# Kernel tuning notes

Measured on AMD Instinct MI355X. Metric: run time of the kernel, lower is better.

Reference implementation:

```python
"""Hybrid decoder trunk: 2 layers, causal.

Even layers: one combined input projection feeding two parallel head groups,
  A = chunked causal gMLP spatial gating (4 channel groups x 128, chunks of 128)
  B = dilated sliding-window attention, LongNet mixture of (window, dilation)
      = (128,1),(512,4),(2048,16), ALiBi penalty, denominator-weighted merge
  outputs concatenated, multiplied by a SiLU gate path, one output projection.
Odd layers: RWKV-7 time mixing (data-dependent decay, vector-valued state
  update), with a Mamba-style SiLU gate before its output projection.
Pre-RMSNorm, plain residual adds, final RMSNorm.

Input  x: (BATCH, SEQ, D_MODEL) float32
Output  : (BATCH, SEQ, D_MODEL)
"""
import math
import jax, jax.numpy as jnp
from jax import lax
import numpy as np

D_MODEL = 1024
BATCH = 2
SEQ = 16384
DEPTH = 2

MIX_WIDTH = D_MODEL
GM_GROUPS = 4
GM_CH = MIX_WIDTH // 2 // GM_GROUPS
GM_CHUNK = 128
GM_WIDTH = GM_GROUPS * GM_CH
ATT_HEADS = 8
ATT_HD = MIX_WIDTH // 2 // ATT_HEADS
ATT_WIDTH = ATT_HEADS * ATT_HD
DILATED_PATTERNS = ((128, 1), (512, 4), (2048, 16))
ATT_BLOCK = 128
DIL_PAD = ATT_BLOCK * 16
IN_EVEN = 2 * GM_WIDTH + 3 * ATT_WIDTH + MIX_WIDTH
RW_HEAD = 64
RW_HEADS = D_MODEL // RW_HEAD
RW_DECAY_LORA = 64
RW_AAA_LORA = 64
RMS_EPS = 1e-6
LNX_EPS = 64e-5
N_EVEN = (DEPTH + 1) // 2
N_ODD = DEPTH // 2


def rmsnorm(x, g):
    xf = x.astype(jnp.float32)
    y = xf * lax.rsqrt(jnp.mean(xf * xf, axis=-1, keepdims=True) + RMS_EPS)
    return (y * g.astype(jnp.float32)).astype(x.dtype)


def alibi_slopes(n_heads):
    s = 2.0 ** (-8.0 * np.arange(1, n_heads + 1) / n_heads)
    return jnp.asarray(s, dtype=jnp.float32)


def dilated_window_attention(q, k, v, window, dilation):
    """q,k,v: (B, S_pad, H, hd). Each query t attends to t - j*dilation, j=0..window/dilation.
    Keys are gathered by stride via a (L, dilation) reshape, then banded 128-blocks.
    Returns normalised output (B,S_pad,H,hd), row max and denominator (B,S_pad,H)."""
    B, S, H, hd = q.shape
    L = S // dilation
    nblk = L // ATT_BLOCK
    reach = window // dilation

    def blocks(t):
        return t.reshape(B, nblk, ATT_BLOCK, dilation, H, hd)

    def with_prev(t):
        prev = jnp.concatenate([jnp.zeros_like(t[:, :1]), t[:, :-1]], axis=1)
        return jnp.concatenate([prev, t], axis=2)

    qb = blocks(q)
    kc = with_prev(blocks(k))
    vc = with_prev(blocks(v))
    s = jnp.einsum('bnqrhc,bnkrhc->bnrhqk', qb, kc).astype(jnp.float32) / math.sqrt(hd)

    qi = jnp.arange(ATT_BLOCK)[:, None]
    kloc = jnp.arange(2 * ATT_BLOCK)[None, :] - ATT_BLOCK
    j = qi - kloc
    blk = jnp.arange(nblk)[:, None, None]
    valid = (j >= 0) & (j <= reach) & (blk * ATT_BLOCK + kloc[None] >= 0)
    bias = -alibi_slopes(H)[:, None, None] * (j * dilation).astype(jnp.float32)
    s = jnp.where(valid[None, :, None, None], s + bias[None, None, None], -jnp.inf)
    m = jnp.max(s, axis=-1, keepdims=True)
    p = jnp.exp(s - m)
    l = jnp.sum(p, axis=-1)
    o = jnp.einsum('bnrhqk,bnkrhc->bnqrhc', p, vc.astype(jnp.float32))
    l_t = l.transpose(0, 1, 4, 2, 3)
    o = (o / l_t[..., None]).reshape(B, S, H, hd)
    m_t = m[..., 0].transpose(0, 1, 4, 2, 3).reshape(B, S, H)
    return o, m_t, l_t.reshape(B, S, H)


def mixed_dilated_attention(q, k, v):
    """q,k,v: (B, S, H, hd). Causal LongNet mixture, combined by softmax denominators."""
    B, S, H, hd = q.shape
    s_pad = -(-S // DIL_PAD) * DIL_PAD
    pad = ((0, 0), (0, s_pad - S), (0, 0), (0, 0))
    qp, kp, vp = jnp.pad(q, pad), jnp.pad(k, pad), jnp.pad(v, pad)
    outs = [dilated_window_attention(qp, kp, vp, w, d) for (w, d) in DILATED_PATTERNS]
    m_all = jnp.stack([o[1] for o in outs], axis=0)
    l_all = jnp.stack([o[2] for o in outs], axis=0)
    o_all = jnp.stack([o[0] for o in outs], axis=0)
    wts = l_all * jnp.exp(m_all - jnp.max(m_all, axis=0, keepdims=True))
    out = jnp.sum(wts[..., None] * o_all, axis=0) / jnp.sum(wts, axis=0)[..., None]
    return out[:, :S].astype(q.dtype)


def even_mixer(h, w_in, gm_norm, gm_ws, gm_b, w_out):
    """Parallel head groups A (chunked gMLP) and B (dilated attention). h: (B,S,D)."""
    B, S, _ = h.shape
    proj = h @ w_in
    splits = list(np.cumsum([GM_WIDTH, GM_WIDTH, ATT_WIDTH, ATT_WIDTH, ATT_WIDTH]))
    u, va, q, k, vb, z = jnp.split(proj, splits, axis=-1)
    u = jax.nn.gelu(u)
    va = rmsnorm(jax.nn.gelu(va).reshape(B, S, GM_GROUPS, GM_CH), gm_norm)
    vch = va.reshape(B, S // GM_CHUNK, GM_CHUNK, GM_GROUPS, GM_CH)
    ws = gm_ws * jnp.tril(jnp.ones((GM_CHUNK, GM_CHUNK), dtype=gm_ws.dtype))[None]
    spatial = jnp.einsum('gts,bnsgc->bntgc', ws, vch) + gm_b.T[:, :, None]
    a_out = u * spatial.reshape(B, S, GM_WIDTH)
    heads = lambda t: t.reshape(B, S, ATT_HEADS, ATT_HD)
    b_out = mixed_dilated_attention(heads(q), heads(k), heads(vb)).reshape(B, S, ATT_WIDTH)
    y = jnp.concatenate([a_out, b_out], axis=-1) * jax.nn.silu(z)
    return y @ w_out


def rwkv7_scan(r, w, k, v, kk, a):
    """All inputs (S, B, H, N) float32. State (B, H, N_v, N_k)."""
    _, B, H, N = r.shape

    def step(state, inp):
        r_t, w_t, k_t, v_t, kk_t, a_t = inp
        sa = jnp.einsum('bhvk,bhk->bhv', state, -kk_t)
        state = (state * w_t[:, :, None, :]
                 + sa[..., None] * (kk_t * a_t)[:, :, None, :]
                 + v_t[..., None] * k_t[:, :, None, :])
        y_t = jnp.einsum('bhvk,bhk->bhv', state, r_t)
        return state, y_t

    state0 = jnp.zeros((B, H, N, N), dtype=jnp.float32)
    _, ys = lax.scan(step, state0, (r, w, k, v, kk, a))
    return ys


def odd_mixer(h, mu, w_r, w_k, w_v, w_g, w0, w1, w2, a0, a1, a2, k_k, k_a, r_k, lnx_w, lnx_b, w_o):
    """RWKV-7 time mixing with SiLU gate path. h: (B,S,D)."""
    B, S, D = h.shape
    f32 = jnp.float32
    xx = jnp.concatenate([jnp.zeros_like(h[:, :1]), h[:, :-1]], axis=1) - h
    xr, xw, xk, xv, xa, xg = [h + xx * mu[i] for i in range(6)]
    r = xr @ w_r
    k = xk @ w_k
    v = xv @ w_v
    g = xg @ w_g
    logw = -jax.nn.softplus(-(w0 + jnp.tanh(xw @ w1) @ w2).astype(f32)) - 0.5
    decay = jnp.exp(-jnp.exp(logw))
    a = jax.nn.sigmoid((a0 + (xa @ a1) @ a2).astype(f32))
    hs = lambda t: t.astype(f32).reshape(B, S, RW_HEADS, RW_HEAD)
    kk = hs(k * k_k)
    kk = kk * lax.rsqrt(jnp.maximum(jnp.sum(kk * kk, axis=-1, keepdims=True), 1e-24))
    k = k.astype(f32) * (1.0 + (a - 1.0) * k_a.astype(f32))
    rh, kh, vh, wh, ah = hs(r), hs(k), hs(v), hs(decay), hs(a)
    tm = lambda t: t.transpose(1, 0, 2, 3)
    ys = rwkv7_scan(tm(rh), tm(wh), tm(kh), tm(vh), tm(kk), tm(ah)).transpose(1, 0, 2, 3)
    mean = jnp.mean(ys, axis=-1, keepdims=True)
    var = jnp.mean((ys - mean) ** 2, axis=-1, keepdims=True)
    y = ((ys - mean) * lax.rsqrt(var + LNX_EPS)).reshape(B, S, D) * lnx_w.astype(f32) + lnx_b.astype(f32)
    bonus = jnp.sum(rh * kh * r_k.astype(f32), axis=-1, keepdims=True) * vh
    y = (y + bonus.reshape(B, S, D)).astype(h.dtype) * jax.nn.silu(g)
    return y @ w_o


def setup_inputs(seed: int = 0) -> dict:
    key = jax.random.key(seed)
    ks = iter(jax.random.split(key, 40))
    nrm = lambda shape, scale: scale * jax.random.normal(next(ks), shape, dtype=jnp.float32)
    D, Ne, No, H, N = D_MODEL, N_EVEN, N_ODD, RW_HEADS, RW_HEAD
    return {
        "x": nrm((BATCH, SEQ, D), 1.0),
        "ln_even": 1.0 + nrm((Ne, D), 0.02),
        "w_in_even": nrm((Ne, D, IN_EVEN), D ** -0.5),
        "gm_norm": 1.0 + nrm((Ne, GM_GROUPS, GM_CH), 0.02),
        "gm_ws": nrm((Ne, GM_GROUPS, GM_CHUNK, GM_CHUNK), 0.5 * GM_CHUNK ** -0.5),
        "gm_b": 1.0 + nrm((Ne, GM_GROUPS, GM_CHUNK), 0.1),
        "w_out_even": nrm((Ne, MIX_WIDTH, D), 0.5 * MIX_WIDTH ** -0.5),
        "ln_odd": 1.0 + nrm((No, D), 0.02),
        "rw_mu": jax.random.uniform(next(ks), (No, 6, D), dtype=jnp.float32),
        "rw_wr": nrm((No, D, D), D ** -0.5),
        "rw_wk": nrm((No, D, D), D ** -0.5),
        "rw_wv": nrm((No, D, D), D ** -0.5),
        "rw_wg": nrm((No, D, D), D ** -0.5),
        "rw_w0": jax.random.uniform(next(ks), (No, D), dtype=jnp.float32, minval=-5.0, maxval=1.0),
        "rw_w1": nrm((No, D, RW_DECAY_LORA), D ** -0.5),
        "rw_w2": nrm((No, RW_DECAY_LORA, D), 0.1 * RW_DECAY_LORA ** -0.5),
        "rw_a0": nrm((No, D), 0.1),
        "rw_a1": nrm((No, D, RW_AAA_LORA), D ** -0.5),
        "rw_a2": nrm((No, RW_AAA_LORA, D), 0.1 * RW_AAA_LORA ** -0.5),
        "rw_kk": 0.85 + nrm((No, D), 0.02),
        "rw_ka": 1.0 + nrm((No, D), 0.02),
        "rw_rk": nrm((No, H, N), 0.1),
        "rw_lnw": 1.0 + nrm((No, D), 0.02),
        "rw_lnb": nrm((No, D), 0.01),
        "rw_wo": nrm((No, D, D), 0.5 * D ** -0.5),
        "final_norm": 1.0 + nrm((D,), 0.02),
    }


def reference(x, ln_even, w_in_even, gm_norm, gm_ws, gm_b, w_out_even,
              ln_odd, rw_mu, rw_wr, rw_wk, rw_wv, rw_wg, rw_w0, rw_w1, rw_w2,
              rw_a0, rw_a1, rw_a2, rw_kk, rw_ka, rw_rk, rw_lnw, rw_lnb, rw_wo,
              final_norm):
    for layer in range(DEPTH):
        i = layer // 2
        if layer % 2 == 0:
            h = rmsnorm(x, ln_even[i])
            x = x + even_mixer(h, w_in_even[i], gm_norm[i], gm_ws[i], gm_b[i], w_out_even[i])
        else:
            h = rmsnorm(x, ln_odd[i])
            x = x + odd_mixer(h, rw_mu[i], rw_wr[i], rw_wk[i], rw_wv[i], rw_wg[i],
                              rw_w0[i], rw_w1[i], rw_w2[i], rw_a0[i], rw_a1[i], rw_a2[i],
                              rw_kk[i], rw_ka[i], rw_rk[i], rw_lnw[i], rw_lnb[i], rw_wo[i])
    return rmsnorm(x, final_norm)
```

## Files before the change

### kernel.hip

```cpp
#include <hip/hip_runtime.h>
#include <hip/hip_cooperative_groups.h>
#include <stdint.h>
#include <cstdio>
namespace cg = cooperative_groups;

#ifndef MEGA
#define MEGA 1
#endif

typedef unsigned short bfu;
using bf16x8 = __attribute__((ext_vector_type(8))) short;
using f32x4 = __attribute__((ext_vector_type(4))) float;
#define DEVI __device__ __forceinline__

constexpr int GSTAGE_BYTES = 2 * 128 * 72 * 2;
constexpr int T_TOK = 32768;
constexpr int SEQ = 16384;
constexpr int SMEM_BYTES = 2 * GSTAGE_BYTES + 4096 + 512;

struct Params {
  const float *x, *ln_even, *w_in, *gm_norm, *gm_ws, *gm_b, *w_out, *ln_odd, *mu, *wr, *wk, *wv, *wg, *w0, *w1, *w2,
      *a0, *a1, *a2, *k_k, *k_a, *r_k, *lnw, *lnb, *wo, *fnorm;
  float* out;
  bfu *WT_in, *WT_out, *WT_3, *WT_o, *W2T, *A2T;
  bfu *H, *U, *GVT, *Q, *K, *VT, *SZ, *Y, *R, *K1, *V1, *SG, *EW, *AA, *YS, *TW, *TA, *GT, *MRT;
  float *G15, *COEF;
};

DEVI float bf2f(unsigned b) { return __uint_as_float(b << 16); }
DEVI unsigned f2bf(float x) {
  const __bf16 h = (__bf16)x;
  return (unsigned)__builtin_bit_cast(unsigned short, h);
}
typedef __bf16 bf16x2_t __attribute__((ext_vector_type(2)));
typedef float float2_t __attribute__((ext_vector_type(2)));
DEVI unsigned pkbf(float a, float b) {
  const float2_t f = {a, b};
  const bf16x2_t h = __builtin_convertvector(f, bf16x2_t);
  return __builtin_bit_cast(unsigned, h);
}
DEVI void unpack8(uint4 v, float* f) {
  f[0] = __uint_as_float(v.x << 16); f[1] = __uint_as_float(v.x & 0xffff0000u);
  f[2] = __uint_as_float(v.y << 16); f[3] = __uint_as_float(v.y & 0xffff0000u);
  f[4] = __uint_as_float(v.z << 16); f[5] = __uint_as_float(v.z & 0xffff0000u);
  f[6] = __uint_as_float(v.w << 16); f[7] = __uint_as_float(v.w & 0xffff0000u);
}
DEVI uint4 pack8(const float* f) {
  uint4 r;
  r.x = pkbf(f[0], f[1]);
  r.y = pkbf(f[2], f[3]);
  r.z = pkbf(f[4], f[5]);
  r.w = pkbf(f[6], f[7]);
  return r;
}
DEVI float sigmoid_(float x) { return 1.f / (1.f + __expf(-x)); }
DEVI float silu_(float x) { return x * sigmoid_(x); }
DEVI float tanh_(float y) { float t = __expf(2.f * y); return 1.f - 2.f / (1.f + t); }
DEVI float gelu_(float x) {
  float y = 0.7978845608028654f * (x + 0.044715f * x * x * x);
  return 0.5f * x * (1.f + tanh_(y));
}
DEVI float wave_sum(float v) {
#pragma unroll
  for (int o = 32; o > 0; o >>= 1) v += __shfl_xor(v, o);
  return v;
}
DEVI float wave_max(float v) {
#pragma unroll
  for (int o = 32; o > 0; o >>= 1) v = fmaxf(v, __shfl_xor(v, o));
  return v;
}
template <int CTRL>
DEVI float dppf(float x) {
  return __int_as_float(__builtin_amdgcn_update_dpp(0, __float_as_int(x), CTRL, 0xF, 0xF, true));
}
DEVI float reduce16(float x) {
  x += dppf<0xB1>(x);
  x += dppf<0x4E>(x);
  x += dppf<0x141>(x);
  x += dppf<0x140>(x);
  return x;
}

constexpr int LROW = 72;
constexpr int GSTAGE = 2 * 128 * LROW;

template <int DIST = 2, class ALoad, class Epi>
DEVI void gemm_tile(char* smem, const ALoad& aload, const bfu* __restrict__ Bt, int ldb, int K, int m0, int n0,
                    const Epi& epi) {
  bfu* sbase = (bfu*)smem;
  const int tid = threadIdx.x, lane = tid & 63, wid = tid >> 6, wr = wid >> 1, wc = wid & 1;
  const int fr = lane & 15, fq = lane >> 4;
  f32x4 acc[4][4];
#pragma unroll
  for (int i = 0; i < 4; ++i)
#pragma unroll
    for (int j = 0; j < 4; ++j) acc[i][j] = f32x4{0.f, 0.f, 0.f, 0.f};
  const int r0 = tid >> 3, kc = (tid & 7) * 8;
  const int nk = K >> 6;
  struct GRegs { typename ALoad::Raw a0, a1, a2, a3; uint4 b0, b1, b2, b3; };
  GRegs g0, g1;
  const bfu* Bp = Bt + (size_t)(n0 + r0) * ldb + kc;
  const size_t ldb32 = (size_t)ldb * 32;
#define GEMM_ISSUE(R, KT)                                   \
  {                                                         \
    const int k0_ = ((KT) << 6);                            \
    R.a0 = aload.load(m0 + r0, k0_ + kc);                   \
    R.a1 = aload.load(m0 + r0 + 32, k0_ + kc);              \
    R.a2 = aload.load(m0 + r0 + 64, k0_ + kc);              \
    R.a3 = aload.load(m0 + r0 + 96, k0_ + kc);              \
    R.b0 = *(const uint4*)(Bp + k0_);                       \
    R.b1 = *(const uint4*)(Bp + ldb32 + k0_);               \
    R.b2 = *(const uint4*)(Bp + 2 * ldb32 + k0_);           \
    R.b3 = *(const uint4*)(Bp + 3 * ldb32 + k0_);           \
  }
#define GEMM_COMMIT(R, S, KT)                               \
  {                                                         \
    const int k1_ = ((KT) << 6) + kc;                       \
    bfu* A_ = sbase + (S) * GSTAGE + r0 * LROW + kc;        \
    bfu* B_ = A_ + 128 * LROW;                              \
    *(uint4*)(A_) = aload.finish(R.a0, m0 + r0, k1_);                   \
    \
    *(uint4*)(A_ + 32 * LROW) = aload.finish(R.a1, m0 + r0 + 32, k1_);  \
    \
    *(uint4*)(A_ + 64 * LROW) = aload.finish(R.a2, m0 + r0 + 64, k1_);  \
    \
    *(uint4*)(A_ + 96 * LROW) = aload.finish(R.a3, m0 + r0 + 96, k1_);  \
    \
    *(uint4*)(B_) = R.b0;                                   \
    *(uint4*)(B_ + 32 * LROW) = R.b1;                       \
    *(uint4*)(B_ + 64 * LROW) = R.b2;                       \
    *(uint4*)(B_ + 96 * LROW) = R.b3;                       \
  }
#define GEMM_COMPUTE(S)                                                                          \
  {                                                                                              \
    const bfu* cA = sbase + (S) * GSTAGE;                                                        \
    const bfu* cB = cA + 128 * LROW;                                                             \
    _Pragma("unroll") for (int ks = 0; ks < 2; ++ks) {                                           \
      bf16x8 af[4], bfv[4];                                                                      \
      _Pragma("unroll") for (int i = 0; i < 4; ++i) {                                            \
        af[i] = *(const bf16x8*)(cA + (wr * 64 + i * 16 + fr) * LROW + ks * 32 + fq * 8);        \
        bfv[i] = *(const bf16x8*)(cB + (wc * 64 + i * 16 + fr) * LROW + ks * 32 + fq * 8);       \
      }                                                                                          \
      _Pragma("unroll") for (int i = 0; i < 4; ++i) _Pragma("unroll") for (int j = 0; j < 4; ++j) \
          acc[i][j] = __builtin_amdgcn_mfma_f32_16x16x32_bf16(af[i], bfv[j], acc[i][j], 0, 0, 0); \
    }                                                                                            \
  }
  const int nkm1 = nk - 1;
  if (DIST == 2) {
    GEMM_ISSUE(g0, 0);
    GEMM_ISSUE(g1, (1 < nkm1 ? 1 : nkm1));
    GEMM_COMMIT(g0, 0, 0);
    GEMM_ISSUE(g0, (2 < nkm1 ? 2 : nkm1));
    __syncthreads();
    if (nk == 1) {
      GEMM_COMPUTE(0);
      __syncthreads();
    } else {
      for (int kt = 0; kt < nk; kt += 2) {
        GEMM_COMMIT(g1, 1, (kt + 1 < nkm1 ? kt + 1 : nkm1));
        GEMM_ISSUE(g1, (kt + 3 < nkm1 ? kt + 3 : nkm1));
        GEMM_COMPUTE(0);
        __syncthreads();
        GEMM_COMMIT(g0, 0, (kt + 2 < nkm1 ? kt + 2 : nkm1));
        GEMM_ISSUE(g0, (kt + 4 < nkm1 ? kt + 4 : nkm1));
        GEMM_COMPUTE(1);
        __syncthreads();
      }
    }
  } else {
    GEMM_ISSUE(g0, 0);
    GEMM_COMMIT(g0, 0, 0);
    GEMM_ISSUE(g0, (1 < nkm1 ? 1 : nkm1));
    __syncthreads();
    for (int kt = 0; kt < nk; kt += 2) {
      GEMM_COMMIT(g0, 1, (kt + 1 < nkm1 ? kt + 1 : nkm1));
      GEMM_ISSUE(g0, (kt + 2 < nkm1 ? kt + 2 : nkm1));
      GEMM_COMPUTE(0);
      __syncthreads();
      GEMM_COMMIT(g0, 0, (kt + 2 < nkm1 ? kt + 2 : nkm1));
      GEMM_ISSUE(g0, (kt + 3 < nkm1 ? kt + 3 : nkm1));
      GEMM_COMPUTE(1);
      __syncthreads();
    }
  }
#pragma unroll
  for (int i = 0; i < 4; ++i)
#pragma unroll
    for (int j = 0; j < 4; ++j) epi(m0 + wr * 64 + i * 16 + fq * 4, n0 + wc * 64 + j * 16 + fr, acc[i][j]);
}

struct TileSched {
  int bid, nb, MT, NT, SM, SN, j, snc;
  bool swz;
  DEVI TileSched(int bid_, int nb_, int MT_, int NT_, int SM_, int SN_)
      : bid(bid_), nb(nb_), MT(MT_), NT(NT_), SM(SM_), SN(SN_), j(0) {
    swz = (nb == 8 * SM * SN);
    snc = (NT + SN - 1) / SN;
  }
  DEVI int next(int& mt, int& nt) {
    if (swz) {
      const int xcd = bid & 7, local = bid >> 3;
      const int s = j * 8 + xcd;
      ++j;
      const int sm = s / snc, sn = s - sm * snc;
      if (sm * SM >= MT) return 0;
      mt = sm * SM + local / SN;
      nt = sn * SN + local % SN;
      return (mt < MT && nt < NT) ? 1 : 2;
    } else {
      const int it = bid + j * nb;
      ++j;
      if (it >= MT * NT) return 0;
      mt = it / NT;
      nt = it - mt * NT;
      return 1;
    }
  }
};

struct ALoadPlain {
  typedef uint4 Raw;
  static constexpr bool kFat = false;
  const bfu* A;
  int lda;
  DEVI Raw load(int row, int k) const { return *(const uint4*)(A + (size_t)row * lda + k); }
  DEVI uint4 finish(const Raw& r, int, int) const { return r; }
};

DEVI void transpose_tile(char* smem, const float* __restrict__ src, int Ns, bfu* __restrict__ dst, int ldd, int noff,
                         int k0, int n0) {
  float(*tile)[65] = (float(*)[65])smem;
  const int tid = threadIdx.x;
  const int kr = tid >> 4, nc = (tid & 15) * 4;
#pragma unroll
  for (int p = 0; p < 4; ++p) {
    float4 v = *(const float4*)(src + (size_t)(k0 + kr + 16 * p) * Ns + n0 + nc);
    tile[kr + 16 * p][nc] = v.x;
    tile[kr + 16 * p][nc + 1] = v.y;
    tile[kr + 16 * p][nc + 2] = v.z;
    tile[kr + 16 * p][nc + 3] = v.w;
  }
  __syncthreads();
  const int nr = tid >> 3, kc = (tid & 7) * 8;
#pragma unroll
  for (int p = 0; p < 2; ++p) {
    const int n = nr + 32 * p;
    float f[8];
#pragma unroll
    for (int j = 0; j < 8; ++j) f[j] = tile[kc + j][n];
    *(uint4*)(dst + (size_t)(noff + n0 + n) * ldd + k0 + kc) = pack8(f);
  }
  __syncthreads();
}

DEVI void rms_row_bf16(const float* __restrict__ src, const float* __restrict__ g, bfu* __restrict__ dst, int lane) {
  float4 v[4];
  float ss = 0.f;
#pragma unroll
  for (int i = 0; i < 4; ++i) {
    v[i] = *(const float4*)(src + lane * 4 + 256 * i);
    ss += v[i].x * v[i].x + v[i].y * v[i].y + v[i].z * v[i].z + v[i].w * v[i].w;
  }
  ss = wave_sum(ss);
  const float rinv = rsqrtf(ss * (1.f / 1024.f) + 1e-6f);
#pragma unroll
  for (int i = 0; i < 4; ++i) {
    float4 gg = *(const float4*)(g + lane * 4 + 256 * i);
    uint2 o;
    o.x = pkbf(v[i].x * rinv * gg.x, v[i].y * rinv * gg.y);
    o.y = pkbf(v[i].z * rinv * gg.z, v[i].w * rinv * gg.w);
    *(uint2*)(dst + lane * 4 + 256 * i) = o;
  }
}

DEVI void phase0(const Params& p, char* smem, int bid, int nb) {
  constexpr int NT_IN = 16 * 56, NT_SQ = 256, NT_SM = 16;
  constexpr int c0 = NT_IN, c1 = c0 + NT_SQ, c2 = c1 + 4 * NT_SQ, c3 = c2 + NT_SM, c4 = c3 + NT_SM, c5 = c4 + NT_SQ,
                c6 = c5 + NT_SM, c7 = c6 + NT_SM, c8 = c7 + 2, c9 = c8 + T_TOK / 4;
  for (int it = bid; it < c9; it += nb) {
    if (it < c0) {
      transpose_tile(smem, p.w_in, 3584, p.WT_in, 1024, 0, (it / 56) * 64, (it % 56) * 64);
    } else if (it < c1) {
      int j = it - c0;
      transpose_tile(smem, p.w_out, 1024, p.WT_out, 1024, 0, (j >> 4) * 64, (j & 15) * 64);
    } else if (it < c2) {
      int j = it - c1;
      int w = j >> 8;
      j &= 255;
      const float* src = (w == 0) ? p.wr : (w == 1) ? p.wk : (w == 2) ? p.wv : p.wg;
      transpose_tile(smem, src, 1024, p.WT_3, 1024, w * 1024, (j >> 4) * 64, (j & 15) * 64);
    } else if (it < c3) {
      int j = it - c2;
      transpose_tile(smem, p.w1, 64, p.WT_3, 1024, 4096, j * 64, 0);
    } else if (it < c4) {
      int j = it - c3;
      transpose_tile(smem, p.a1, 64, p.WT_3, 1024, 4224, j * 64, 0);
    } else if (it < c5) {
      int j = it - c4;
      transpose_tile(smem, p.wo, 1024, p.WT_o, 1024, 0, (j >> 4) * 64, (j & 15) * 64);
    } else if (it < c6) {
      int j = it - c5;
      transpose_tile(smem, p.w2, 1024, p.W2T, 64, 0, 0, j * 64);
    } else if (it < c7) {
      int j = it - c6;
      transpose_tile(smem, p.a2, 1024, p.A2T, 64, 0, 0, j * 64);
    } else if (it < c8) {
      int j = it - c7;
      bfu* dst = p.WT_3 + (size_t)(j == 0 ? 4160 : 4288) * 1024;
      for (int e = threadIdx.x; e < 64 * 1024 / 8; e += 256) *(uint4*)(dst + e * 8) = uint4{0, 0, 0, 0};
    } else {
      int row = (it - c8) * 4 + (threadIdx.x >> 6);
      rms_row_bf16(p.x + (size_t)row * 1024, p.ln_even, p.H + (size_t)row * 1024, threadIdx.x & 63);
    }
  }
}

struct Epi1 {
  const Params* p;
  int nt;
  DEVI void operator()(int row, int col, f32x4 v) const {
    if (nt < 4) {
#pragma unroll
      for (int i = 0; i < 4; ++i) p->U[(size_t)(row + i) * 512 + col] = (bfu)f2bf(gelu_(v[i]));
    } else if (nt < 8) {
      const int g = nt - 4, chunk = row >> 7, s = row & 127, c = col & 127;
      uint2 o;
      o.x = pkbf(gelu_(v[0]), gelu_(v[1]));
      o.y = pkbf(gelu_(v[2]), gelu_(v[3]));
      *(uint2*)(p->GVT + ((size_t)((chunk * 4 + g) * 128 + c)) * 128 + s) = o;
    } else if (nt < 12) {
#pragma unroll
      for (int i = 0; i < 4; ++i) p->Q[(size_t)(row + i) * 512 + col - 1024] = (bfu)f2bf(v[i]);
    } else if (nt < 16) {
#pragma unroll
      for (int i = 0; i < 4; ++i) p->K[(size_t)(row + i) * 512 + col - 1536] = (bfu)f2bf(v[i]);
    } else if (nt < 20) {
      const int cc = col - 2048, hh = cc >> 6, dim = cc & 63;
      const int b = row >> 14, s = row & (SEQ - 1);
      bfu* base = p->VT + ((size_t)((b * 8 + hh) * 64 + dim)) * SEQ;
      uint2 o;
      o.x = pkbf(v[0], v[1]);
      o.y = pkbf(v[2], v[3]);
      *(uint2*)(base + s) = o;
      bfu* b1 = base + (size_t)16 * 64 * SEQ;
#pragma unroll
      for (int i = 0; i < 4; ++i) b1[i * (SEQ / 4) + (s >> 2)] = (bfu)f2bf(v[i]);
      bfu* b2 = base + (size_t)2 * 16 * 64 * SEQ;
#pragma unroll
      for (int i = 0; i < 4; ++i) b2[((s + i) & 15) * (SEQ / 16) + (s >> 4)] = (bfu)f2bf(v[i]);
    } else {
#pragma unroll
      for (int i = 0; i < 4; ++i) p->SZ[(size_t)(row + i) * 1024 + col - 2560] = (bfu)f2bf(silu_(v[i]));
    }
  }
};

DEVI void phase1(const Params& p, char* smem, int bid, int nb) {
  constexpr int NT = 28, MT = T_TOK / 128;
  ALoadPlain al{p.H, 1024};
  TileSched ts(bid, nb, MT, NT, 16, 4);
  int mt, nt, st;
  while ((st = ts.next(mt, nt)) != 0) {
    if (st != 1) continue;
    Epi1 epi{&p, nt};
    gemm_tile(smem, al, p.WT_in, 1024, 1024, mt * 128, nt * 128, epi);
  }
}

struct ALoadWs {
  struct Raw { float4 a, b; };
  static constexpr bool kFat = true;
  const float* ws;
  const float* rinv;
  DEVI Raw load(int t, int s0) const {
    Raw r;
    r.a = *(const float4*)(ws + t * 128 + s0);
    r.b = *(const float4*)(ws + t * 128 + s0 + 4);
    return r;
  }
  DEVI uint4 finish(const Raw& r, int t, int s0) const {
    float f[8] = {r.a.x, r.a.y, r.a.z, r.a.w, r.b.x, r.b.y, r.b.z, r.b.w};
#pragma unroll
    for (int j = 0; j < 8; ++j) f[j] = (s0 + j <= t) ? f[j] * rinv[s0 + j] : 0.f;
    return pack8(f);
  }
};
struct EpiGm {
  const Params* p;
  int chunk, g;
  DEVI void operator()(int t, int c, f32x4 v) const {
    const float gn = p->gm_norm[g * 128 + c];
#pragma unroll
    for (int i = 0; i < 4; ++i) {
      const float val = v[i] * gn + p->gm_b[g * 128 + t + i];
      const size_t tok = (size_t)chunk * 128 + t + i;
      const float u = bf2f(p->U[tok * 512 + g * 128 + c]);
      const float sz = bf2f(p->SZ[tok * 1024 + g * 128 + c]);
      p->Y[tok * 1024 + g * 128 + c] = (bfu)f2bf(u * val * sz);
    }
  }
};

DEVI void gmlp_item(const Params& p, char* smem, int item) {
  const int chunk = item >> 2, g = item & 3;
  const bfu* gv = p.GVT + (size_t)item * 128 * 128;
  float* rinv = (float*)(smem + 2 * GSTAGE_BYTES);
  const int tid = threadIdx.x;
  if (tid < 128) {
    float ss = 0.f;
    for (int c = 0; c < 128; ++c) {
      float v = bf2f(gv[c * 128 + tid]);
      ss += v * v;
    }
    rinv[tid] = rsqrtf(ss * (1.f / 128.f) + 1e-6f);
  }
  __syncthreads();
  ALoadWs al{p.gm_ws + (size_t)g * 128 * 128, rinv};
  EpiGm epi{&p, chunk, g};
  gemm_tile(smem, al, gv, 128, 128, 0, 0, epi);
}

DEVI void attn_item(const Params& p, char* smem, int item) {
  const int qb = item & 63, bh = item >> 6, b = bh >> 3, h = bh & 7;
  const int q0 = qb * 256;
  bfu* Ob = (bfu*)smem;
  float* Mb = (float*)(smem + 32768);
  float* Lb = Mb + 256;
  const int tid = threadIdx.x, lane = tid & 63, wid = tid >> 6;
  const int qi = lane & 15, g = lane >> 4;
  const float slope = exp2f(-(float)(h + 1));
  const size_t tokb = (size_t)b * SEQ;
#pragma unroll 1
  for (int pi = 0; pi < 3; ++pi) {
    const int dshift = 2 * pi, d = 1 << dshift;
    const bfu* VT = p.VT + (size_t)pi * ((size_t)16 * 64 * SEQ) + (size_t)bh * 64 * SEQ;
#pragma unroll 1
    for (int u = wid; u < 16; u += 4) {
      const int r = u & (d - 1), tile = u >> dshift;
      const int sq0 = (q0 >> dshift) + tile * 16;
      const int sk0 = sq0 - 144;
      const int posq = ((sq0 + qi) << dshift) + r;
      const bfu* qp = p.Q + (tokb + posq) * 512 + h * 64 + g * 8;
      const bf16x8 qf0 = *(const bf16x8*)qp, qf1 = *(const bf16x8*)(qp + 32);
      const bfu* kbase = p.K + (tokb + r) * 512 + h * 64 + g * 8;
      const bfu* vbase = VT + (size_t)qi * SEQ + r * (SEQ >> dshift);
      bf16x8 kf[2][2];
      uint2 vf[4][2];
      auto loadkv = [&](int it) {
#pragma unroll
        for (int tt = 0; tt < 2; ++tt) {
          int sk = sk0 + (2 * it + tt) * 16 + qi;
          sk = sk < 0 ? 0 : sk;
          const bfu* kp = kbase + ((size_t)sk << dshift) * 512;
          kf[tt][0] = *(const bf16x8*)kp;
          kf[tt][1] = *(const bf16x8*)(kp + 32);
        }
        int kidx0 = sk0 + 32 * it + 4 * g, kidx1 = kidx0 + 16;
        kidx0 = kidx0 < 0 ? 0 : kidx0;
        kidx1 = kidx1 < 0 ? 0 : kidx1;
#pragma unroll
        for (int m = 0; m < 4; ++m) {
          vf[m][0] = *(const uint2*)(vbase + (size_t)(16 * m) * SEQ + kidx0);
          vf[m][1] = *(const uint2*)(vbase + (size_t)(16 * m) * SEQ + kidx1);
        }
      };
      loadkv(0);
      float mrun = -1e30f, l = 0.f;
      f32x4 O[4];
#pragma unroll
      for (int m = 0; m < 4; ++m) O[m] = f32x4{0.f, 0.f, 0.f, 0.f};
#pragma unroll 1
      for (int it = 0; it < 5; ++it) {
        bf16x8 ck[2][2];
        uint2 cv[4][2];
#pragma unroll
        for (int a = 0; a < 2; ++a)
#pragma unroll
          for (int c = 0; c < 2; ++c) ck[a][c] = kf[a][c];
#pragma unroll
        for (int m = 0; m < 4; ++m) {
          cv[m][0] = vf[m][0];
          cv[m][1] = vf[m][1];
        }
        if (it < 4) loadkv(it + 1);
        f32x4 S[2];
#pragma unroll
        for (int tt = 0; tt < 2; ++tt) {
          f32x4 z = {0.f, 0.f, 0.f, 0.f};
          z = __builtin_amdgcn_mfma_f32_16x16x32_bf16(ck[tt][0], qf0, z, 0, 0, 0);
          z = __builtin_amdgcn_mfma_f32_16x16x32_bf16(ck[tt][1], qf1, z, 0, 0, 0);
          S[tt] = z;
        }
        float mx = -INFINITY;
#pragma unroll
        for (int tt = 0; tt < 2; ++tt)
#pragma unroll
          for (int e = 0; e < 4; ++e) {
            const int kk = (2 * it + tt) * 16 + 4 * g + e;
            const int j = 144 + qi - kk;
            const bool valid = (j >= 0) && (j <= 128) && (sk0 + kk >= 0);
            const float sv = valid ? S[tt][e] * 0.125f - slope * (float)(j << dshift) : -INFINITY;
            S[tt][e] = sv;
            mx = fmaxf(mx, sv);
          }
        mx = fmaxf(mx, __shfl_xor(mx, 16));
        mx = fmaxf(mx, __shfl_xor(mx, 32));
        const float mnew = fmaxf(mrun, mx);
        const float alpha = __expf(mrun - mnew);
        mrun = mnew;
        float ls = 0.f;
#pragma unroll
        for (int tt = 0; tt < 2; ++tt)
#pragma unroll
          for (int e = 0; e < 4; ++e) {
            const float pe = __expf(S[tt][e] - mnew);
            S[tt][e] = pe;
            ls += pe;
          }
        l = l * alpha + ls;
        uint4 pk;
        pk.x = pkbf(S[0][0], S[0][1]);
        pk.y = pkbf(S[0][2], S[0][3]);
        pk.z = pkbf(S[1][0], S[1][1]);
        pk.w = pkbf(S[1][2], S[1][3]);
        const bf16x8 pf = __builtin_bit_cast(bf16x8, pk);
#pragma unroll
        for (int m = 0; m < 4; ++m) {
          O[m] *= alpha;
          const uint4 vv = {cv[m][0].x, cv[m][0].y, cv[m][1].x, cv[m][1].y};
          O[m] = __builtin_amdgcn_mfma_f32_16x16x32_bf16(__builtin_bit_cast(bf16x8, vv), pf, O[m], 0, 0, 0);
        }
      }
      l += __shfl_xor(l, 16);
      l += __shfl_xor(l, 32);
      const float mx = mrun;
      const float il = 1.f / l;
      const int ql = ((tile * 16 + qi) << dshift) + r;
      float wo = 0.f, wn = 1.f;
      float mnew = mx, lnew = l;
      if (pi > 0) {
        const float mo = Mb[ql], lo = Lb[ql];
        mnew = fmaxf(mo, mx);
        wo = lo * __expf(mo - mnew);
        wn = l * __expf(mx - mnew);
        lnew = wo + wn;
        const float inv = 1.f / lnew;
        wo *= inv;
        wn *= inv;
      }
      wn *= il;
#pragma unroll
      for (int m = 0; m < 4; ++m) {
        bfu* op = Ob + ql * 64 + 16 * m + 4 * g;
        float o[4];
        if (pi > 0) {
          const uint2 ov = *(const uint2*)op;
          o[0] = wo * bf2f(ov.x & 0xffffu) + wn * O[m][0];
          o[1] = wo * bf2f(ov.x >> 16) + wn * O[m][1];
          o[2] = wo * bf2f(ov.y & 0xffffu) + wn * O[m][2];
          o[3] = wo * bf2f(ov.y >> 16) + wn * O[m][3];
        } else {
#pragma unroll
          for (int e = 0; e < 4; ++e) o[e] = wn * O[m][e];
        }
        if (pi < 2) {
          uint2 w;
          w.x = pkbf(o[0], o[1]);
          w.y = pkbf(o[2], o[3]);
          *(uint2*)op = w;
        } else {
          const size_t oi = (tokb + q0 + ql) * 1024 + 512 + h * 64 + 16 * m + 4 * g;
          const uint2 sz = *(const uint2*)(p.SZ + oi);
          uint2 w;
          w.x = pkbf(o[0] * bf2f(sz.x & 0xffffu), o[1] * bf2f(sz.x >> 16));
          w.y = pkbf(o[2] * bf2f(sz.y & 0xffffu), o[3] * bf2f(sz.y >> 16));
          *(uint2*)(p.Y + oi) = w;
        }
      }
      if (pi < 2 && g == 0) {
        Mb[ql] = mnew;
        Lb[ql] = lnew;
      }
    }
    __syncthreads();
  }
}

DEVI void phase2(const Params& p, char* smem, int bid, int nb) {
  constexpr int NG = (T_TOK / 128) * 4;
  constexpr int NA = 16 * 64;
  for (int it = bid; it < NG + NA; it += nb) {
    if (it < NA) {
      attn_item(p, smem, it);
    } else {
      gmlp_item(p, smem, it - NA);
    }
  }
}

struct Epi3 {
  const Params* p;
  DEVI void operator()(int row, int col, f32x4 v) const {
#pragma unroll
    for (int i = 0; i < 4; ++i) {
      const size_t idx = (size_t)(row + i) * 1024 + col;
      p->out[idx] = p->x[idx] + v[i];
    }
  }
};
DEVI void phase3(const Params& p, char* smem, int bid, int nb) {
  ALoadPlain al{p.Y, 1024};
  Epi3 epi{&p};
  TileSched ts(bid, nb, T_TOK / 128, 8, 8, 8);
  int mt, nt, st;
  while ((st = ts.next(mt, nt)) != 0) {
    if (st != 1) continue;
    gemm_tile(smem, al, p.WT_out, 1024, 1024, mt * 128, nt * 128, epi);
  }
}
DEVI void phase3b(const Params& p, int bid, int nb) {
  for (int it = bid; it < T_TOK / 4; it += nb) {
    const int row = it * 4 + (threadIdx.x >> 6);
    rms_row_bf16(p.out + (size_t)row * 1024, p.ln_odd, p.H + (size_t)row * 1024, threadIdx.x & 63);
  }
}

struct ALoadMix {
  struct Raw { uint4 c, p; };
  static constexpr bool kFat = true;
  const bfu* H;
  const float* mu;
  DEVI Raw load(int row, int k) const {
    Raw r;
    r.c = *(const uint4*)(H + (size_t)row * 1024 + k);
    const int prow = ((row & (SEQ - 1)) != 0) ? row - 1 : row;
    r.p = *(const uint4*)(H + (size_t)prow * 1024 + k);
    return r;
  }
  DEVI uint4 finish(const Raw& r, int row, int k) const {
    float c[8], pv[8];
    unpack8(r.c, c);
    unpack8(r.p, pv);
    const float first = ((row & (SEQ - 1)) != 0) ? 1.f : 0.f;
    const float4 m0 = *(const float4*)(mu + k), m1 = *(const float4*)(mu + k + 4);
    const float mm[8] = {m0.x, m0.y, m0.z, m0.w, m1.x, m1.y, m1.z, m1.w};
#pragma unroll
    for (int j = 0; j < 8; ++j) c[j] = c[j] + (pv[j] * first - c[j]) * mm[j];
    return pack8(c);
  }
};
struct Epi4 {
  const Params* p;
  int nt;
  DEVI void operator()(int row, int col, f32x4 v) const {
    if (nt < 8) {
#pragma unroll
      for (int i = 0; i < 4; ++i) p->R[(size_t)(row + i) * 1024 + col] = (bfu)f2bf(v[i]);
    } else if (nt < 16) {
#pragma unroll
      for (int i = 0; i < 4; ++i) p->K1[(size_t)(row + i) * 1024 + col - 1024] = (bfu)f2bf(v[i]);
    } else if (nt < 24) {
#pragma unroll
      for (int i = 0; i < 4; ++i) p->V1[(size_t)(row + i) * 1024 + col - 2048] = (bfu)f2bf(v[i]);
    } else if (nt < 32) {
#pragma unroll
      for (int i = 0; i < 4; ++i) p->SG[(size_t)(row + i) * 1024 + col - 3072] = (bfu)f2bf(silu_(v[i]));
    } else if (nt == 32) {
      const int c = col - 4096;
      if (c < 64) {
#pragma unroll
        for (int i = 0; i < 4; ++i) p->TW[(size_t)(row + i) * 64 + c] = (bfu)f2bf(tanh_(v[i]));
      }
    } else {
      const int c = col - 4224;
      if (c < 64) {
#pragma unroll
        for (int i = 0; i < 4; ++i) p->TA[(size_t)(row + i) * 64 + c] = (bfu)f2bf(v[i]);
      }
    }
  }
};
DEVI void phase4_tile(const Params& p, char* smem, int mt, int nt) {
  float* smu = (float*)(smem + 2 * GSTAGE_BYTES);
  const int mi = (nt < 8) ? 0 : (nt < 16) ? 2 : (nt < 24) ? 3 : (nt < 32) ? 5 : (nt == 32) ? 1 : 4;
  *(float4*)(smu + threadIdx.x * 4) = *(const float4*)(p.mu + mi * 1024 + threadIdx.x * 4);
  __syncthreads();
  ALoadMix al{p.H, smu};
  Epi4 epi{&p, nt};
  gemm_tile<1>(smem, al, p.WT_3, 1024, 1024, mt * 128, nt * 128, epi);
}
DEVI void phase4(const Params& p, char* smem, int bid, int nb) {
  {
    TileSched ts(bid, nb, T_TOK / 128, 32, 8, 8);
    int mt, nt, st;
    while ((st = ts.next(mt, nt)) != 0) {
      if (st != 1) continue;
      phase4_tile(p, smem, mt, nt);
    }
  }
  for (int it = bid; it < (T_TOK / 128) * 2; it += nb) phase4_tile(p, smem, it >> 1, 32 + (it & 1));
}

struct Epi5w {
  const Params* p;
  DEVI void operator()(int row, int col, f32x4 v) const {
    const float w0 = p->w0[col];
#pragma unroll
    for (int i = 0; i < 4; ++i) p->EW[(size_t)(row + i) * 1024 + col] = (bfu)f2bf(0.6065306597126334f * sigmoid_(w0 + v[i]));
  }
};
struct Epi5a {
  const Params* p;
  DEVI void operator()(int row, int col, f32x4 v) const {
    const float a0 = p->a0[col];
#pragma unroll
    for (int i = 0; i < 4; ++i) p->AA[(size_t)(row + i) * 1024 + col] = (bfu)f2bf(sigmoid_(a0 + v[i]));
  }
};
DEVI void phase5(const Params& p, char* smem, int bid, int nb) {
  constexpr int N1 = (T_TOK / 128) * 8;
  for (int it = bid; it < 2 * N1; it += nb) {
    if (it < N1) {
      ALoadPlain al{p.TW, 64};
      Epi5w epi{&p};
      gemm_tile(smem, al, p.W2T, 64, 64, (it >> 3) * 128, (it & 7) * 128, epi);
    } else {
      const int j = it - N1;
      ALoadPlain al{p.TA, 64};
      Epi5a epi{&p};
      gemm_tile(smem, al, p.A2T, 64, 64, (j >> 3) * 128, (j & 7) * 128, epi);
    }
  }
}

DEVI void unpack4(uint2 v, float* f) {
  f[0] = __uint_as_float(v.x << 16); f[1] = __uint_as_float(v.x & 0xffff0000u);
  f[2] = __uint_as_float(v.y << 16); f[3] = __uint_as_float(v.y & 0xffff0000u);
}
DEVI uint2 pack4(const float* f) {
  uint2 r;
  r.x = pkbf(f[0], f[1]);
  r.y = pkbf(f[2], f[3]);
  return r;
}

DEVI void scanx_item(const Params& p, char* smem, int item) {
  const int bh = item & 31, c = item >> 5;
  const int b = bh >> 4, h = bh & 15;
  const size_t rowbase = ((size_t)b * SEQ + (size_t)c * 16) * 1024 + h * 64;
  float* sA = (float*)smem;
  float* sR = sA + 16 * 68;
  float* sBt = sR + 16 * 68;
  float* sKt = sBt + 16 * 68;
  float* sE = sKt + 16 * 68;
  float* sMab = sE + 16 * 64;
  float* sMak = sMab + 256;
  const int tid = threadIdx.x;
  const int tau = tid >> 4, c4 = (tid & 15) * 4;
  const size_t o = rowbase + (size_t)tau * 1024 + c4;
  float r[4], k[4], ew[4], a[4], vv[4];
  unpack4(*(const uint2*)(p.R + o), r);
  unpack4(*(const uint2*)(p.K1 + o), k);
  unpack4(*(const uint2*)(p.EW + o), ew);
  unpack4(*(const uint2*)(p.AA + o), a);
  unpack4(*(const uint2*)(p.V1 + o), vv);
  float kk[4], kp[4], bb[4];
  float ss = 0.f, cf = 0.f;
#pragma unroll
  for (int j = 0; j < 4; ++j) {
    const int ch = h * 64 + c4 + j;
    kk[j] = k[j] * p.k_k[ch];
    ss += kk[j] * kk[j];
    kp[j] = k[j] * (1.f + (a[j] - 1.f) * p.k_a[ch]);
    cf += r[j] * kp[j] * p.r_k[ch];
  }
  ss = reduce16(ss);
  cf = reduce16(cf);
  const float rn = rsqrtf(fmaxf(ss, 1e-24f));
#pragma unroll
  for (int j = 0; j < 4; ++j) {
    kk[j] *= rn;
    bb[j] = kk[j] * a[j];
    sE[tau * 64 + c4 + j] = ew[j];
  }
  if ((tid & 15) == 0) p.COEF[((size_t)b * SEQ + (size_t)c * 16 + tau) * 16 + h] = cf;
  __syncthreads();
  float Li[4] = {0.f, 0.f, 0.f, 0.f}, L15[4] = {0.f, 0.f, 0.f, 0.f};
#pragma unroll
  for (int i = 0; i < 16; ++i) {
    const float4 e = *(const float4*)(sE + i * 64 + c4);
    const float m = (i <= tau) ? 1.f : 0.f;
    Li[0] += m * e.x; Li[1] += m * e.y; Li[2] += m * e.z; Li[3] += m * e.w;
    L15[0] += e.x; L15[1] += e.y; L15[2] += e.z; L15[3] += e.w;
  }
  float rt[4], bhat[4], khat[4];
#pragma unroll
  for (int j = 0; j < 4; ++j) {
    const float ep = __expf(Li[j]), em = __expf(-Li[j]), eh = __expf(-(L15[j] - Li[j]));
    const float at = -kk[j] * __expf(-(Li[j] - ew[j]));
    rt[j] = r[j] * em;
    sA[tau * 68 + c4 + j] = at;
    sR[tau * 68 + c4 + j] = rt[j];
    sBt[tau * 68 + c4 + j] = bb[j] * ep;
    sKt[tau * 68 + c4 + j] = kp[j] * ep;
    bhat[j] = bb[j] * eh;
    khat[j] = kp[j] * eh;
  }
  *(uint2*)(p.R + o) = pack4(rt);
#pragma unroll
  for (int j = 0; j < 4; ++j) {
    const int lin = (c4 + j) * 16 + tau;
    const size_t off = rowbase + (size_t)(lin >> 6) * 1024 + (lin & 63);
    p.EW[off] = (bfu)f2bf(bhat[j]);
    p.K1[off] = (bfu)f2bf(khat[j]);
    p.V1[off] = (bfu)f2bf(vv[j]);
  }
  if (tau == 0) {
    float4 gq = {__expf(-L15[0]), __expf(-L15[1]), __expf(-L15[2]), __expf(-L15[3])};
    *(float4*)(p.G15 + (size_t)item * 64 + c4) = gq;
  }
  __syncthreads();
  {
    const int i = tid >> 4, tq = tid & 15;
    float mab = 0.f, mak = 0.f, mrb = 0.f, mrk = 0.f;
#pragma unroll
    for (int kq = 0; kq < 64; kq += 4) {
      const float4 bi = *(const float4*)(sBt + i * 68 + kq);
      const float4 ki = *(const float4*)(sKt + i * 68 + kq);
      const float4 aq = *(const float4*)(sA + tq * 68 + kq);
      const float4 rq = *(const float4*)(sR + tq * 68 + kq);
      mab += bi.x * aq.x + bi.y * aq.y + bi.z * aq.z + bi.w * aq.w;
      mak += ki.x * aq.x + ki.y * aq.y + ki.z * aq.z + ki.w * aq.w;
      mrb += bi.x * rq.x + bi.y * rq.y + bi.z * rq.z + bi.w * rq.w;
      mrk += ki.x * rq.x + ki.y * rq.y + ki.z * rq.z + ki.w * rq.w;
    }
    if (!(i < tq)) { mab = 0.f; mak = 0.f; }
    if (!(i <= tq)) { mrb = 0.f; mrk = 0.f; }
    sMab[i * 16 + tq] = mab;
    sMak[i * 16 + tq] = mak;
    bfu* mr = p.MRT + (size_t)item * 512 + tq * 32 + (i >> 2) * 8 + (i & 3);
    mr[0] = (bfu)f2bf(mrb);
    mr[4] = (bfu)f2bf(mrk);
  }
  __syncthreads();
  if (tid < 80) {
    float x[16];
#pragma unroll
    for (int t = 0; t < 16; ++t) {
      float accv = (tid < 64) ? sA[t * 68 + tid] : sMak[(tid - 64) * 16 + t];
#pragma unroll
      for (int i = 0; i < t; ++i) accv += x[i] * sMab[i * 16 + t];
      x[t] = accv;
    }
    if (tid < 64) {
#pragma unroll
      for (int t = 0; t < 16; ++t) p.AA[rowbase + (size_t)t * 1024 + tid] = (bfu)f2bf(x[t]);
    } else {
#pragma unroll
      for (int t = 0; t < 16; ++t) p.GT[(size_t)item * 256 + t * 16 + (tid - 64)] = (bfu)f2bf(x[t]);
    }
  }
  __syncthreads();
}
DEVI void phase6x(const Params& p, char* smem, int bid, int nb) {
  for (int it = bid; it < (SEQ / 16) * 32; it += nb) scanx_item(p, smem, it);
}

DEVI bf16x8 mk8(uint2 a, uint2 b) {
  const uint4 v = {a.x, a.y, b.x, b.y};
  return __builtin_bit_cast(bf16x8, v);
}
DEVI uint2 packacc(f32x4 a) {
  uint2 r;
  r.x = pkbf(a[0], a[1]);
  r.y = pkbf(a[2], a[3]);
  return r;
}
constexpr int SCH = 4;
constexpr int SROW = 136;
constexpr int SARR = 16 * SROW;
constexpr int SOFF_GT = 5 * SARR;
constexpr int SOFF_MR = SOFF_GT + 512;
constexpr int SOFF_G15 = SOFF_MR + 1024;
constexpr int SIMG = SOFF_G15 + 256;
#define SCANS_ISSUE(P, SC)                                                                           \
  {                                                                                                  \
    const size_t tokbase_ = ((size_t)b * SEQ + (size_t)(SC) * SCH * 16) * 1024 + h * 64;            \
    const size_t o0_ = tokbase_ + (size_t)(cl0 * 16 + row0) * 1024 + c80 * 8;                        \
    const size_t o1_ = tokbase_ + (size_t)((cl0 + 2) * 16 + row0) * 1024 + c80 * 8;                  \
    P##a0 = *(const uint4*)(p.AA + o0_);                                                             \
    P##r0 = *(const uint4*)(p.R + o0_);                                                              \
    P##e0 = *(const uint4*)(p.EW + o0_);                                                             \
    P##k0 = *(const uint4*)(p.K1 + o0_);                                                             \
    P##v0 = *(const uint4*)(p.V1 + o0_);                                                             \
    P##a1 = *(const uint4*)(p.AA + o1_);                                                             \
    P##r1 = *(const uint4*)(p.R + o1_);                                                              \
    P##e1 = *(const uint4*)(p.EW + o1_);                                                             \
    P##k1 = *(const uint4*)(p.K1 + o1_);                                                             \
    P##v1 = *(const uint4*)(p.V1 + o1_);                                                             \
    const size_t it0_ = (size_t)((SC) * SCH) * 32 + b * 16 + h;                                      \
    const char* ga_ = (const char*)(p.GT + (it0_ + (size_t)(tid >> 5) * 32) * 256 + (tid & 31) * 8); \
    const char* gb_ = (const char*)(p.G15 + (it0_ + (size_t)(t2 >> 4) * 32) * 64 + (t2 & 15) * 4);   \
    P##gm = *(const uint4*)(tid < 128 ? ga_ : gb_);                                                  \
    P##mr = *(const uint4*)(p.MRT + (it0_ + (size_t)(tid >> 6) * 32) * 512 + (tid & 63) * 8);        \
  }
#define SCANS_COMMIT(P)                                                                              \
  {                                                                                                  \
    char* b0_ = smem + cl0 * SIMG + row0 * SROW + c80 * 16;                                          \
    char* b1_ = b0_ + 2 * SIMG;                                                                      \
    *(uint2*)(b0_) = uint2{P##a0.x, P##a0.y};  *(uint2*)(b0_ + 8) = uint2{P##a0.z, P##a0.w};          \
    *(uint2*)(b0_ + SARR) = uint2{P##r0.x, P##r0.y};  *(uint2*)(b0_ + SARR + 8) = uint2{P##r0.z, P##r0.w};          \
    *(uint2*)(b0_ + 2 * SARR) = uint2{P##e0.x, P##e0.y};  *(uint2*)(b0_ + 2 * SARR + 8) = uint2{P##e0.z, P##e0.w};  \
    *(uint2*)(b0_ + 3 * SARR) = uint2{P##k0.x, P##k0.y};  *(uint2*)(b0_ + 3 * SARR + 8) = uint2{P##k0.z, P##k0.w};  \
    *(uint2*)(b0_ + 4 * SARR) = uint2{P##v0.x, P##v0.y};  *(uint2*)(b0_ + 4 * SARR + 8) = uint2{P##v0.z, P##v0.w};  \
    *(uint2*)(b1_) = uint2{P##a1.x, P##a1.y};  *(uint2*)(b1_ + 8) = uint2{P##a1.z, P##a1.w};          \
    *(uint2*)(b1_ + SARR) = uint2{P##r1.x, P##r1.y};  *(uint2*)(b1_ + SARR + 8) = uint2{P##r1.z, P##r1.w};          \
    *(uint2*)(b1_ + 2 * SARR) = uint2{P##e1.x, P##e1.y};  *(uint2*)(b1_ + 2 * SARR + 8) = uint2{P##e1.z, P##e1.w};  \
    *(uint2*)(b1_ + 3 * SARR) = uint2{P##k1.x, P##k1.y};  *(uint2*)(b1_ + 3 * SARR + 8) = uint2{P##k1.z, P##k1.w};  \
    *(uint2*)(b1_ + 4 * SARR) = uint2{P##v1.x, P##v1.y};  *(uint2*)(b1_ + 4 * SARR + 8) = uint2{P##v1.z, P##v1.w};  \
    if (tid < 128) {                                                                                 \
      *(uint4*)(smem + (tid >> 5) * SIMG + SOFF_GT + (tid & 31) * 16) = P##gm;                       \
    } else if (tid < 192) {                                                                          \
      *(uint4*)(smem + (t2 >> 4) * SIMG + SOFF_G15 + (t2 & 15) * 16) = P##gm;                        \
    }                                                                                                \
    *(uint4*)(smem + (tid >> 6) * SIMG + SOFF_MR + (tid & 63) * 16) = P##mr;                         \
  }
#define SCANS_COMPUTE(SCI)                                                                           \
  _Pragma("unroll 1") for (int cl = 0; cl < SCH; ++cl) {                                             \
    const char* img = smem + cl * SIMG;                                                              \
    const bf16x8 sB0 = mk8(packacc(acc[0]), packacc(acc[1]));                                        \
    const bf16x8 sB1 = mk8(packacc(acc[2]), packacc(acc[3]));                                        \
    const uint2 vb = *(const uint2*)(img + 4 * SARR + vrow * SROW + vcol * 2);                       \
    const uint2 gt = *(const uint2*)(img + SOFF_GT + (q * 16 + 4 * g) * 2);                          \
    f32x4 Z = {0.f, 0.f, 0.f, 0.f};                                                                  \
    Z = __builtin_amdgcn_mfma_f32_16x16x32_bf16(mk8(gt, zero2), mk8(vb, zero2), Z, 0, 0, 0);         \
    f32x4 Y = {0.f, 0.f, 0.f, 0.f};                                                                  \
    {                                                                                                \
      const char* wp = img + q * SROW + (4 * g) * 2;                                                 \
      const bf16x8 wf0 = mk8(*(const uint2*)(wp), *(const uint2*)(wp + 32));                         \
      const bf16x8 rf0 = mk8(*(const uint2*)(wp + SARR), *(const uint2*)(wp + SARR + 32));           \
      const bf16x8 wf1 = mk8(*(const uint2*)(wp + 64), *(const uint2*)(wp + 96));                    \
      const bf16x8 rf1 = mk8(*(const uint2*)(wp + SARR + 64), *(const uint2*)(wp + SARR + 96));      \
      Z = __builtin_amdgcn_mfma_f32_16x16x32_bf16(wf0, sB0, Z, 0, 0, 0);                             \
      Y = __builtin_amdgcn_mfma_f32_16x16x32_bf16(rf0, sB0, Y, 0, 0, 0);                             \
      Z = __builtin_amdgcn_mfma_f32_16x16x32_bf16(wf1, sB1, Z, 0, 0, 0);                             \
      Y = __builtin_amdgcn_mfma_f32_16x16x32_bf16(rf1, sB1, Y, 0, 0, 0);                             \
    }                                                                                                \
    const bf16x8 zvB = mk8(packacc(Z), vb);                                                          \
    const uint4 mr = *(const uint4*)(img + SOFF_MR + (q * 32 + g * 8) * 2);                          \
    Y = __builtin_amdgcn_mfma_f32_16x16x32_bf16(__builtin_bit_cast(bf16x8, mr), zvB, Y, 0, 0, 0);    \
    _Pragma("unroll") for (int n = 0; n < 4; ++n) {                                                  \
      const int ch = 16 * n + q;                                                                     \
      const char* bp = img + 2 * SARR + (ch >> 2) * SROW + ((ch & 3) * 16 + 4 * g) * 2;              \
      const bf16x8 bkf = mk8(*(const uint2*)(bp), *(const uint2*)(bp + SARR));                       \
      const float4 g15 = *(const float4*)(img + SOFF_G15 + (16 * n + 4 * g) * 4);                    \
      f32x4 scv = acc[n];                                                                            \
      scv[0] *= g15.x; scv[1] *= g15.y; scv[2] *= g15.z; scv[3] *= g15.w;                            \
      acc[n] = __builtin_amdgcn_mfma_f32_16x16x32_bf16(bkf, zvB, scv, 0, 0, 0);                      \
    }                                                                                                \
    const int c = (SCI) * SCH + cl;                                                                  \
    _Pragma("unroll") for (int e = 0; e < 4; ++e)                                                    \
        yout[(size_t)(c * 16 + 4 * g + e) * 1024] = (bfu)f2bf(Y[e]);                                 \
  }
DEVI void scans_block(const Params& p, char* smem, int bh) {
  const int b = bh >> 4, h = bh & 15;
  const int lane = threadIdx.x & 63, vs = threadIdx.x >> 6, q = lane & 15, g = lane >> 4;
  f32x4 acc[4];
#pragma unroll
  for (int n = 0; n < 4; ++n) acc[n] = f32x4{0.f, 0.f, 0.f, 0.f};
  const uint2 zero2 = {0u, 0u};
  bfu* yout = p.YS + ((size_t)b * SEQ) * 1024 + h * 64 + vs * 16 + q;
  const int tid = threadIdx.x;
  const int t2 = (tid - 128) & 63;
  const int cl0 = tid >> 7, row0 = (tid >> 3) & 15, c80 = tid & 7;
  uint4 Aa0, Aa1, Ar0, Ar1, Ae0, Ae1, Ak0, Ak1, Av0, Av1, Agm, Amr;
  constexpr int NSC = SEQ / 16 / SCH;
  const int vrow = vs * 4 + (q >> 2), vcol = (q & 3) * 16 + 4 * g;
  SCANS_ISSUE(A, 0);
  SCANS_COMMIT(A);
  __syncthreads();
#pragma unroll 1
  for (int sc = 0; sc < NSC; ++sc) {
    SCANS_ISSUE(A, (sc + 1 < NSC ? sc + 1 : NSC - 1));
    SCANS_COMPUTE(sc);
    __syncthreads();
    SCANS_COMMIT(A);
    __syncthreads();
  }
}
DEVI void phase6(const Params& p, char* smem, int bid, int nb) {
  for (int it = bid; it < 32; it += nb) scans_block(p, smem, it);
}

DEVI void phase6b(const Params& p, int bid, int nb) {
  for (int it = bid; it < T_TOK * 16 / 4; it += nb) {
    const int task = it * 4 + (threadIdx.x >> 6);
    const int lane = threadIdx.x & 63;
    const int t = task >> 4, h = task & 15;
    const size_t idx = (size_t)t * 1024 + h * 64 + lane;
    const int c = h * 64 + lane;
    const float ys = bf2f(p.YS[idx]);
    const float mean = wave_sum(ys) * (1.f / 64.f);
    const float dv = ys - mean;
    const float var = wave_sum(dv * dv) * (1.f / 64.f);
    float y = dv * rsqrtf(var + 64e-5f) * p.lnw[c] + p.lnb[c];
    const int tb = t & ~15, tau = t & 15;
    const float v = bf2f(p.V1[(size_t)(tb + (lane >> 2)) * 1024 + h * 64 + (lane & 3) * 16 + tau]);
    const float bon = p.COEF[(size_t)t * 16 + h];
    y = (y + bon * v) * bf2f(p.SG[idx]);
    p.YS[idx] = (bfu)f2bf(y);
  }
}

struct Epi7 {
  const Params* p;
  DEVI void operator()(int row, int col, f32x4 v) const {
#pragma unroll
    for (int i = 0; i < 4; ++i) {
      const size_t idx = (size_t)(row + i) * 1024 + col;
      p->out[idx] = p->out[idx] + v[i];
    }
  }
};
DEVI void phase7(const Params& p, char* smem, int bid, int nb) {
  ALoadPlain al{p.YS, 1024};
  Epi7 epi{&p};
  TileSched ts(bid, nb, T_TOK / 128, 8, 8, 8);
  int mt, nt, st;
  while ((st = ts.next(mt, nt)) != 0) {
    if (st != 1) continue;
    gemm_tile(smem, al, p.WT_o, 1024, 1024, mt * 128, nt * 128, epi);
  }
}
DEVI void phase8(const Params& p, int bid, int nb) {
  for (int it = bid; it < T_TOK / 4; it += nb) {
    const int row = it * 4 + (threadIdx.x >> 6);
    const int lane = threadIdx.x & 63;
    float* src = p.out + (size_t)row * 1024;
    float4 v[4];
    float ss = 0.f;
#pragma unroll
    for (int i = 0; i < 4; ++i) {
      v[i] = *(const float4*)(src + lane * 4 + 256 * i);
      ss += v[i].x * v[i].x + v[i].y * v[i].y + v[i].z * v[i].z + v[i].w * v[i].w;
    }
    ss = wave_sum(ss);
    const float rinv = rsqrtf(ss * (1.f / 1024.f) + 1e-6f);
#pragma unroll
    for (int i = 0; i < 4; ++i) {
      float4 g = *(const float4*)(p.fnorm + lane * 4 + 256 * i);
      float4 o = {v[i].x * rinv * g.x, v[i].y * rinv * g.y, v[i].z * rinv * g.z, v[i].w * rinv * g.w};
      *(float4*)(src + lane * 4 + 256 * i) = o;
    }
  }
}

template <int PH>
DEVI void run_phase(const Params& p, char* smem, int bid, int nb) {
  if (PH == 0) phase0(p, smem, bid, nb);
  if (PH == 1) phase1(p, smem, bid, nb);
  if (PH == 2) phase2(p, smem, bid, nb);
  if (PH == 3) phase3(p, smem, bid, nb);
  if (PH == 4) phase3b(p, bid, nb);
  if (PH == 5) phase4(p, smem, bid, nb);
  if (PH == 6) phase5(p, smem, bid, nb);
  if (PH == 7) phase6x(p, smem, bid, nb);
  if (PH == 8) phase6(p, smem, bid, nb);
  if (PH == 9) phase6b(p, bid, nb);
  if (PH == 10) phase7(p, smem, bid, nb);
  if (PH == 11) phase8(p, bid, nb);
}

template <int PH>
__global__ void __launch_bounds__(256, 2) phase_kernel(Params p) {
  extern __shared__ __attribute__((aligned(16))) char smem[];
  run_phase<PH>(p, smem, blockIdx.x, gridDim.x);
}

#ifndef REP_MASK
#define REP_MASK 0
#endif
template <int PH>
DEVI void mega_phase(const Params& p, char* smem, cg::grid_group& grid, int bid, int nb) {
  run_phase<PH>(p, smem, bid, nb);
  if ((REP_MASK >> PH) & 1) {
    grid.sync();
    run_phase<PH>(p, smem, bid, nb);
  }
}
__global__ void __launch_bounds__(256, 2) mega_kernel(Params p) {
  extern __shared__ __attribute__((aligned(16))) char smem[];
  cg::grid_group grid = cg::this_grid();
  const int bid = blockIdx.x, nb = gridDim.x;
  mega_phase<0>(p, smem, grid, bid, nb); grid.sync();
  mega_phase<1>(p, smem, grid, bid, nb); grid.sync();
  mega_phase<2>(p, smem, grid, bid, nb); grid.sync();
  mega_phase<3>(p, smem, grid, bid, nb); grid.sync();
  mega_phase<4>(p, smem, grid, bid, nb); grid.sync();
  mega_phase<5>(p, smem, grid, bid, nb); grid.sync();
  mega_phase<6>(p, smem, grid, bid, nb); grid.sync();
  mega_phase<7>(p, smem, grid, bid, nb); grid.sync();
  mega_phase<8>(p, smem, grid, bid, nb); grid.sync();
  mega_phase<9>(p, smem, grid, bid, nb); grid.sync();
  mega_phase<10>(p, smem, grid, bid, nb); grid.sync();
  mega_phase<11>(p, smem, grid, bid, nb);
}

extern "C" void kernel_launch(void* const* d_in, const int* in_sizes, int n_in, void* d_out, int out_size, void* d_ws,
                              size_t ws_size, hipStream_t stream) {
  Params p{};
  const float** fp = (const float**)&p;
  for (int i = 0; i < 26; ++i) fp[i] = (const float*)d_in[i];
  p.out = (float*)d_out;
  char* w = (char*)d_ws;
  size_t off = 0;
  auto take = [&](size_t bytes) {
    char* r = w + off;
    off += (bytes + 255) & ~(size_t)255;
    return (bfu*)r;
  };
  p.WT_in = take((size_t)3584 * 1024 * 2);
  p.WT_out = take((size_t)1024 * 1024 * 2);
  p.WT_3 = take((size_t)4352 * 1024 * 2);
  p.WT_o = take((size_t)1024 * 1024 * 2);
  p.W2T = take((size_t)1024 * 64 * 2);
  p.A2T = take((size_t)1024 * 64 * 2);
  p.TW = take((size_t)T_TOK * 64 * 2);
  p.TA = take((size_t)T_TOK * 64 * 2);
  const size_t SLOT = (size_t)T_TOK * 1024 * 2;
  bfu* slot0 = take(SLOT);
  bfu* slots = take(6 * SLOT);
  p.H = slot0;
  p.AA = slot0;
  p.U = slots;
  p.GVT = slots + SLOT / 4;
  p.Q = slots + 2 * (SLOT / 4);
  p.K = slots + 3 * (SLOT / 4);
  p.VT = slots + 4 * (SLOT / 4);
  p.SZ = slots + 7 * (SLOT / 4);
  p.Y = slots + 9 * (SLOT / 4);
  p.R = slots;
  p.K1 = slots + 1 * (SLOT / 2);
  p.V1 = slots + 2 * (SLOT / 2);
  p.SG = slots + 3 * (SLOT / 2);
  p.EW = slots + 4 * (SLOT / 2);
  p.YS = slots + 5 * (SLOT / 2);
  p.G15 = (float*)p.TW;
  p.GT = p.WT_in;
  p.MRT = take((size_t)(SEQ / 16) * 32 * 512 * 2);
  p.COEF = (float*)take((size_t)T_TOK * 16 * 4);
  if (off > ws_size) {
    fprintf(stderr, "workspace too small: need %zu have %zu\n", off, ws_size);
    return;
  }
#if MEGA
  static int grid_blocks = 0;
  if (!grid_blocks) {
    int dev = 0, cus = 0, per_cu = 0;
    (void)hipGetDevice(&dev);
    (void)hipDeviceGetAttribute(&cus, hipDeviceAttributeMultiprocessorCount, dev);
    (void)hipFuncSetAttribute((const void*)mega_kernel, hipFuncAttributeMaxDynamicSharedMemorySize, SMEM_BYTES);
    (void)hipOccupancyMaxActiveBlocksPerMultiprocessor(&per_cu, mega_kernel, 256, SMEM_BYTES);
    grid_blocks = cus * per_cu;
  }
  void* args[] = {&p};
  hipError_t e = hipLaunchCooperativeKernel((void*)mega_kernel, dim3(grid_blocks), dim3(256), args, SMEM_BYTES, stream);
  if (e != hipSuccess) fprintf(stderr, "cooperative launch failed: %s (grid %d)\n", hipGetErrorString(e), grid_blocks);
#else
  const int G = 2048;
  phase_kernel<0><<<G, 256, SMEM_BYTES, stream>>>(p);
  phase_kernel<1><<<G, 256, SMEM_BYTES, stream>>>(p);
  phase_kernel<2><<<G, 256, SMEM_BYTES, stream>>>(p);
  phase_kernel<3><<<G, 256, SMEM_BYTES, stream>>>(p);
  phase_kernel<4><<<G, 256, SMEM_BYTES, stream>>>(p);
  phase_kernel<5><<<G, 256, SMEM_BYTES, stream>>>(p);
  phase_kernel<6><<<G, 256, SMEM_BYTES, stream>>>(p);
  phase_kernel<7><<<G, 256, SMEM_BYTES, stream>>>(p);
  phase_kernel<8><<<32, 256, SMEM_BYTES, stream>>>(p);
  phase_kernel<9><<<G, 256, SMEM_BYTES, stream>>>(p);
  phase_kernel<10><<<G, 256, SMEM_BYTES, stream>>>(p);
  phase_kernel<11><<<G, 256, SMEM_BYTES, stream>>>(p);
#endif
}
```

Before: 4.075 ms.

## Swap MFMA operands for row-contiguous epilogues, vectorize stores, widen scan chunks

Adds a template switch that swaps the MFMA A/B operands so each lane holds four consecutive columns, letting most GEMM epilogues issue packed 8-byte bf16 or float4 stores instead of four strided scalar stores. The token-shift A loader now loads four consecutive rows per thread and reuses each row as the previous row for the next, cutting redundant global loads. The gMLP RMS-norm reduction is parallelised across all threads. The scan kernel processes six 16-token chunks per stage instead of four and hoists its LDS loads ahead of the MFMAs behind a scheduling barrier. The changes raise register pressure in the scan and add a ragged final stage.

```diff
diff --git a/kernel.hip b/kernel.hip
--- a/kernel.hip
+++ b/kernel.hip
@@ -53,6 +53,17 @@
   r.w = pkbf(f[6], f[7]);
   return r;
 }
+DEVI void unpack4(uint2 v, float* f) {
+  f[0] = __uint_as_float(v.x << 16); f[1] = __uint_as_float(v.x & 0xffff0000u);
+  f[2] = __uint_as_float(v.y << 16); f[3] = __uint_as_float(v.y & 0xffff0000u);
+}
+DEVI uint2 pack4(const float* f) {
+  uint2 r;
+  r.x = pkbf(f[0], f[1]);
+  r.y = pkbf(f[2], f[3]);
+  return r;
+}
+
 DEVI float sigmoid_(float x) { return 1.f / (1.f + __expf(-x)); }
 DEVI float silu_(float x) { return x * sigmoid_(x); }
 DEVI float tanh_(float y) { float t = __expf(2.f * y); return 1.f - 2.f / (1.f + t); }
@@ -85,7 +96,7 @@
 constexpr int LROW = 72;
 constexpr int GSTAGE = 2 * 128 * LROW;
 
-template <int DIST = 2, class ALoad, class Epi>
+template <int DIST = 2, bool SW = true, class ALoad, class Epi>
 DEVI void gemm_tile(char* smem, const ALoad& aload, const bfu* __restrict__ Bt, int ldb, int K, int m0, int n0,
                     const Epi& epi) {
   bfu* sbase = (bfu*)smem;
@@ -98,17 +109,20 @@
     for (int j = 0; j < 4; ++j) acc[i][j] = f32x4{0.f, 0.f, 0.f, 0.f};
   const int r0 = tid >> 3, kc = (tid & 7) * 8;
   const int nk = K >> 6;
-  struct GRegs { typename ALoad::Raw a0, a1, a2, a3; uint4 b0, b1, b2, b3; };
+  struct GRegs { typename ALoad::Raw a0, a1, a2, a3; uint4 ap, b0, b1, b2, b3; };
   GRegs g0, g1;
   const bfu* Bp = Bt + (size_t)(n0 + r0) * ldb + kc;
   const size_t ldb32 = (size_t)ldb * 32;
+  constexpr int ARS = ALoad::kConsec ? 1 : 32;
+  const int ar0 = ALoad::kConsec ? 4 * r0 : r0;
 #define GEMM_ISSUE(R, KT)                                   \
   {                                                         \
     const int k0_ = ((KT) << 6);                            \
-    R.a0 = aload.load(m0 + r0, k0_ + kc);                   \
-    R.a1 = aload.load(m0 + r0 + 32, k0_ + kc);              \
-    R.a2 = aload.load(m0 + r0 + 64, k0_ + kc);              \
-    R.a3 = aload.load(m0 + r0 + 96, k0_ + kc);              \
+    R.ap = aload.loadprev(m0 + ar0, k0_ + kc);              \
+    R.a0 = aload.load(m0 + ar0, k0_ + kc);                  \
+    R.a1 = aload.load(m0 + ar0 + ARS, k0_ + kc);            \
+    R.a2 = aload.load(m0 + ar0 + 2 * ARS, k0_ + kc);        \
+    R.a3 = aload.load(m0 + ar0 + 3 * ARS, k0_ + kc);        \
     R.b0 = *(const uint4*)(Bp + k0_);                       \
     R.b1 = *(const uint4*)(Bp + ldb32 + k0_);               \
     R.b2 = *(const uint4*)(Bp + 2 * ldb32 + k0_);           \
@@ -117,16 +131,12 @@
 #define GEMM_COMMIT(R, S, KT)                               \
   {                                                         \
     const int k1_ = ((KT) << 6) + kc;                       \
-    bfu* A_ = sbase + (S) * GSTAGE + r0 * LROW + kc;        \
-    bfu* B_ = A_ + 128 * LROW;                              \
-    *(uint4*)(A_) = aload.finish(R.a0, m0 + r0, k1_);                   \
-    \
-    *(uint4*)(A_ + 32 * LROW) = aload.finish(R.a1, m0 + r0 + 32, k1_);  \
-    \
-    *(uint4*)(A_ + 64 * LROW) = aload.finish(R.a2, m0 + r0 + 64, k1_);  \
-    \
-    *(uint4*)(A_ + 96 * LROW) = aload.finish(R.a3, m0 + r0 + 96, k1_);  \
-    \
+    bfu* A_ = sbase + (S) * GSTAGE + ar0 * LROW + kc;       \
+    bfu* B_ = sbase + (S) * GSTAGE + 128 * LROW + r0 * LROW + kc;   \
+    *(uint4*)(A_) = aload.finish(R.a0, R.ap, m0 + ar0, k1_);                                 \
+    *(uint4*)(A_ + ARS * LROW) = aload.finish(R.a1, aload.asprev(R.a0), m0 + ar0 + ARS, k1_);          \
+    *(uint4*)(A_ + 2 * ARS * LROW) = aload.finish(R.a2, aload.asprev(R.a1), m0 + ar0 + 2 * ARS, k1_);  \
+    *(uint4*)(A_ + 3 * ARS * LROW) = aload.finish(R.a3, aload.asprev(R.a2), m0 + ar0 + 3 * ARS, k1_);  \
     *(uint4*)(B_) = R.b0;                                   \
     *(uint4*)(B_ + 32 * LROW) = R.b1;                       \
     *(uint4*)(B_ + 64 * LROW) = R.b2;                       \
@@ -143,7 +153,8 @@
         bfv[i] = *(const bf16x8*)(cB + (wc * 64 + i * 16 + fr) * LROW + ks * 32 + fq * 8);       \
       }                                                                                          \
       _Pragma("unroll") for (int i = 0; i < 4; ++i) _Pragma("unroll") for (int j = 0; j < 4; ++j) \
-          acc[i][j] = __builtin_amdgcn_mfma_f32_16x16x32_bf16(af[i], bfv[j], acc[i][j], 0, 0, 0); \
+          acc[i][j] = SW ? __builtin_amdgcn_mfma_f32_16x16x32_bf16(bfv[j], af[i], acc[i][j], 0, 0, 0)     \
+                         : __builtin_amdgcn_mfma_f32_16x16x32_bf16(af[i], bfv[j], acc[i][j], 0, 0, 0);    \
     }                                                                                            \
   }
   const int nkm1 = nk - 1;
@@ -187,7 +198,10 @@
 #pragma unroll
   for (int i = 0; i < 4; ++i)
 #pragma unroll
-    for (int j = 0; j < 4; ++j) epi(m0 + wr * 64 + i * 16 + fq * 4, n0 + wc * 64 + j * 16 + fr, acc[i][j]);
+    for (int j = 0; j < 4; ++j) {
+      if (SW) epi(m0 + wr * 64 + i * 16 + fr, n0 + wc * 64 + j * 16 + fq * 4, acc[i][j]);
+      else epi(m0 + wr * 64 + i * 16 + fq * 4, n0 + wc * 64 + j * 16 + fr, acc[i][j]);
+    }
 }
 
 struct TileSched {
@@ -222,10 +236,13 @@
 struct ALoadPlain {
   typedef uint4 Raw;
   static constexpr bool kFat = false;
+  static constexpr bool kConsec = false;
   const bfu* A;
   int lda;
   DEVI Raw load(int row, int k) const { return *(const uint4*)(A + (size_t)row * lda + k); }
-  DEVI uint4 finish(const Raw& r, int, int) const { return r; }
+  DEVI uint4 loadprev(int, int) const { return uint4{0u, 0u, 0u, 0u}; }
+  DEVI uint4 asprev(const Raw&) const { return uint4{0u, 0u, 0u, 0u}; }
+  DEVI uint4 finish(const Raw& r, const uint4&, int, int) const { return r; }
 };
 
 DEVI void transpose_tile(char* smem, const float* __restrict__ src, int Ns, bfu* __restrict__ dst, int ldd, int noff,
@@ -316,26 +333,17 @@
   }
 }
 
-struct Epi1 {
+struct Epi1T {
   const Params* p;
   int nt;
   DEVI void operator()(int row, int col, f32x4 v) const {
-    if (nt < 4) {
-#pragma unroll
-      for (int i = 0; i < 4; ++i) p->U[(size_t)(row + i) * 512 + col] = (bfu)f2bf(gelu_(v[i]));
-    } else if (nt < 8) {
+    if (nt < 8) {
       const int g = nt - 4, chunk = row >> 7, s = row & 127, c = col & 127;
       uint2 o;
       o.x = pkbf(gelu_(v[0]), gelu_(v[1]));
       o.y = pkbf(gelu_(v[2]), gelu_(v[3]));
       *(uint2*)(p->GVT + ((size_t)((chunk * 4 + g) * 128 + c)) * 128 + s) = o;
-    } else if (nt < 12) {
-#pragma unroll
-      for (int i = 0; i < 4; ++i) p->Q[(size_t)(row + i) * 512 + col - 1024] = (bfu)f2bf(v[i]);
-    } else if (nt < 16) {
-#pragma unroll
-      for (int i = 0; i < 4; ++i) p->K[(size_t)(row + i) * 512 + col - 1536] = (bfu)f2bf(v[i]);
-    } else if (nt < 20) {
+    } else {
       const int cc = col - 2048, hh = cc >> 6, dim = cc & 63;
       const int b = row >> 14, s = row & (SEQ - 1);
       bfu* base = p->VT + ((size_t)((b * 8 + hh) * 64 + dim)) * SEQ;
@@ -349,9 +357,27 @@
       bfu* b2 = base + (size_t)2 * 16 * 64 * SEQ;
 #pragma unroll
       for (int i = 0; i < 4; ++i) b2[((s + i) & 15) * (SEQ / 16) + (s >> 4)] = (bfu)f2bf(v[i]);
+    }
+  }
+};
+struct Epi1C {
+  const Params* p;
+  int nt;
+  DEVI void operator()(int row, int col, f32x4 v) const {
+    uint2 o;
+    if (nt < 4) {
+      o.x = pkbf(gelu_(v[0]), gelu_(v[1]));
+      o.y = pkbf(gelu_(v[2]), gelu_(v[3]));
+      *(uint2*)(p->U + (size_t)row * 512 + col) = o;
+    } else if (nt < 16) {
+      o.x = pkbf(v[0], v[1]);
+      o.y = pkbf(v[2], v[3]);
+      bfu* dst = (nt < 12) ? p->Q + (size_t)row * 512 + col - 1024 : p->K + (size_t)row * 512 + col - 1536;
+      *(uint2*)dst = o;
     } else {
-#pragma unroll
-      for (int i = 0; i < 4; ++i) p->SZ[(size_t)(row + i) * 1024 + col - 2560] = (bfu)f2bf(silu_(v[i]));
+      o.x = pkbf(silu_(v[0]), silu_(v[1]));
+      o.y = pkbf(silu_(v[2]), silu_(v[3]));
+      *(uint2*)(p->SZ + (size_t)row * 1024 + col - 2560) = o;
     }
   }
 };
@@ -363,14 +389,20 @@
   int mt, nt, st;
   while ((st = ts.next(mt, nt)) != 0) {
     if (st != 1) continue;
-    Epi1 epi{&p, nt};
-    gemm_tile(smem, al, p.WT_in, 1024, 1024, mt * 128, nt * 128, epi);
+    if ((nt >= 4 && nt < 8) || (nt >= 16 && nt < 20)) {
+      Epi1T epi{&p, nt};
+      gemm_tile<2, false>(smem, al, p.WT_in, 1024, 1024, mt * 128, nt * 128, epi);
+    } else {
+      Epi1C epi{&p, nt};
+      gemm_tile<2, true>(smem, al, p.WT_in, 1024, 1024, mt * 128, nt * 128, epi);
+    }
   }
 }
 
 struct ALoadWs {
   struct Raw { float4 a, b; };
   static constexpr bool kFat = true;
+  static constexpr bool kConsec = false;
   const float* ws;
   const float* rinv;
   DEVI Raw load(int t, int s0) const {
@@ -379,7 +411,9 @@
     r.b = *(const float4*)(ws + t * 128 + s0 + 4);
     return r;
   }
-  DEVI uint4 finish(const Raw& r, int t, int s0) const {
+  DEVI uint4 loadprev(int, int) const { return uint4{0u, 0u, 0u, 0u}; }
+  DEVI uint4 asprev(const Raw&) const { return uint4{0u, 0u, 0u, 0u}; }
+  DEVI uint4 finish(const Raw& r, const uint4&, int t, int s0) const {
     float f[8] = {r.a.x, r.a.y, r.a.z, r.a.w, r.b.x, r.b.y, r.b.z, r.b.w};
 #pragma unroll
     for (int j = 0; j < 8; ++j) f[j] = (s0 + j <= t) ? f[j] * rinv[s0 + j] : 0.f;
@@ -390,15 +424,16 @@
   const Params* p;
   int chunk, g;
   DEVI void operator()(int t, int c, f32x4 v) const {
-    const float gn = p->gm_norm[g * 128 + c];
-#pragma unroll
-    for (int i = 0; i < 4; ++i) {
-      const float val = v[i] * gn + p->gm_b[g * 128 + t + i];
-      const size_t tok = (size_t)chunk * 128 + t + i;
-      const float u = bf2f(p->U[tok * 512 + g * 128 + c]);
-      const float sz = bf2f(p->SZ[tok * 1024 + g * 128 + c]);
-      p->Y[tok * 1024 + g * 128 + c] = (bfu)f2bf(u * val * sz);
-    }
+    const float4 gn = *(const float4*)(p->gm_norm + g * 128 + c);
+    const float bias = p->gm_b[g * 128 + t];
+    const size_t tok = (size_t)chunk * 128 + t;
+    float u[4], sz[4];
+    unpack4(*(const uint2*)(p->U + tok * 512 + g * 128 + c), u);
+    unpack4(*(const uint2*)(p->SZ + tok * 1024 + g * 128 + c), sz);
+    uint2 o;
+    o.x = pkbf(u[0] * (v[0] * gn.x + bias) * sz[0], u[1] * (v[1] * gn.y + bias) * sz[1]);
+    o.y = pkbf(u[2] * (v[2] * gn.z + bias) * sz[2], u[3] * (v[3] * gn.w + bias) * sz[3]);
+    *(uint2*)(p->Y + tok * 1024 + g * 128 + c) = o;
   }
 };
 
@@ -407,13 +442,28 @@
   const bfu* gv = p.GVT + (size_t)item * 128 * 128;
   float* rinv = (float*)(smem + 2 * GSTAGE_BYTES);
   const int tid = threadIdx.x;
-  if (tid < 128) {
-    float ss = 0.f;
-    for (int c = 0; c < 128; ++c) {
-      float v = bf2f(gv[c * 128 + tid]);
-      ss += v * v;
-    }
-    rinv[tid] = rsqrtf(ss * (1.f / 128.f) + 1e-6f);
+  {
+    float* sred = rinv + 128;
+    const int s4 = (tid & 31) * 4, cg = tid >> 5;
+    uint2 raw[16];
+#pragma unroll
+    for (int i = 0; i < 16; ++i) raw[i] = *(const uint2*)(gv + (cg * 16 + i) * 128 + s4);
+    float ss[4] = {0.f, 0.f, 0.f, 0.f};
+#pragma unroll
+    for (int i = 0; i < 16; ++i) {
+      float f[4];
+      unpack4(raw[i], f);
+#pragma unroll
+      for (int j = 0; j < 4; ++j) ss[j] += f[j] * f[j];
+    }
+    *(float4*)(sred + cg * 128 + s4) = float4{ss[0], ss[1], ss[2], ss[3]};
+    __syncthreads();
+    if (tid < 128) {
+      float t = 0.f;
+#pragma unroll
+      for (int i = 0; i < 8; ++i) t += sred[i * 128 + tid];
+      rinv[tid] = rsqrtf(t * (1.f / 128.f) + 1e-6f);
+    }
   }
   __syncthreads();
   ALoadWs al{p.gm_ws + (size_t)g * 128 * 128, rinv};
@@ -602,11 +652,10 @@
 struct Epi3 {
   const Params* p;
   DEVI void operator()(int row, int col, f32x4 v) const {
-#pragma unroll
-    for (int i = 0; i < 4; ++i) {
-      const size_t idx = (size_t)(row + i) * 1024 + col;
-      p->out[idx] = p->x[idx] + v[i];
-    }
+    const size_t idx = (size_t)row * 1024 + col;
+    const float4 x = *(const float4*)(p->x + idx);
+    const float4 o = {x.x + v[0], x.y + v[1], x.z + v[2], x.w + v[3]};
+    *(float4*)(p->out + idx) = o;
   }
 };
 DEVI void phase3(const Params& p, char* smem, int bid, int nb) {
@@ -627,21 +676,21 @@
 }
 
 struct ALoadMix {
-  struct Raw { uint4 c, p; };
+  typedef uint4 Raw;
   static constexpr bool kFat = true;
+  static constexpr bool kConsec = true;
   const bfu* H;
   const float* mu;
-  DEVI Raw load(int row, int k) const {
-    Raw r;
-    r.c = *(const uint4*)(H + (size_t)row * 1024 + k);
+  DEVI Raw load(int row, int k) const { return *(const uint4*)(H + (size_t)row * 1024 + k); }
+  DEVI uint4 loadprev(int row, int k) const {
     const int prow = ((row & (SEQ - 1)) != 0) ? row - 1 : row;
-    r.p = *(const uint4*)(H + (size_t)prow * 1024 + k);
-    return r;
-  }
-  DEVI uint4 finish(const Raw& r, int row, int k) const {
+    return *(const uint4*)(H + (size_t)prow * 1024 + k);
+  }
+  DEVI uint4 asprev(const Raw& r) const { return r; }
+  DEVI uint4 finish(const Raw& r, const uint4& pr, int row, int k) const {
     float c[8], pv[8];
-    unpack8(r.c, c);
-    unpack8(r.p, pv);
+    unpack8(r, c);
+    unpack8(pr, pv);
     const float first = ((row & (SEQ - 1)) != 0) ? 1.f : 0.f;
     const float4 m0 = *(const float4*)(mu + k), m1 = *(const float4*)(mu + k + 4);
     const float mm[8] = {m0.x, m0.y, m0.z, m0.w, m1.x, m1.y, m1.z, m1.w};
@@ -654,29 +703,30 @@
   const Params* p;
   int nt;
   DEVI void operator()(int row, int col, f32x4 v) const {
-    if (nt < 8) {
-#pragma unroll
-      for (int i = 0; i < 4; ++i) p->R[(size_t)(row + i) * 1024 + col] = (bfu)f2bf(v[i]);
-    } else if (nt < 16) {
-#pragma unroll
-      for (int i = 0; i < 4; ++i) p->K1[(size_t)(row + i) * 1024 + col - 1024] = (bfu)f2bf(v[i]);
-    } else if (nt < 24) {
-#pragma unroll
-      for (int i = 0; i < 4; ++i) p->V1[(size_t)(row + i) * 1024 + col - 2048] = (bfu)f2bf(v[i]);
+    uint2 o;
+    if (nt < 24) {
+      o.x = pkbf(v[0], v[1]);
+      o.y = pkbf(v[2], v[3]);
+      bfu* dst = (nt < 8) ? p->R + (size_t)row * 1024 + col
+                          : (nt < 16) ? p->K1 + (size_t)row * 1024 + col - 1024 : p->V1 + (size_t)row * 1024 + col - 2048;
+      *(uint2*)dst = o;
     } else if (nt < 32) {
-#pragma unroll
-      for (int i = 0; i < 4; ++i) p->SG[(size_t)(row + i) * 1024 + col - 3072] = (bfu)f2bf(silu_(v[i]));
+      o.x = pkbf(silu_(v[0]), silu_(v[1]));
+      o.y = pkbf(silu_(v[2]), silu_(v[3]));
+      *(uint2*)(p->SG + (size_t)row * 1024 + col - 3072) = o;
     } else if (nt == 32) {
       const int c = col - 4096;
       if (c < 64) {
-#pragma unroll
-        for (int i = 0; i < 4; ++i) p->TW[(size_t)(row + i) * 64 + c] = (bfu)f2bf(tanh_(v[i]));
+        o.x = pkbf(tanh_(v[0]), tanh_(v[1]));
+        o.y = pkbf(tanh_(v[2]), tanh_(v[3]));
+        *(uint2*)(p->TW + (size_t)row * 64 + c) = o;
       }
     } else {
       const int c = col - 4224;
       if (c < 64) {
-#pragma unroll
-        for (int i = 0; i < 4; ++i) p->TA[(size_t)(row + i) * 64 + c] = (bfu)f2bf(v[i]);
+        o.x = pkbf(v[0], v[1]);
+        o.y = pkbf(v[2], v[3]);
+        *(uint2*)(p->TA + (size_t)row * 64 + c) = o;
       }
     }
   }
@@ -705,17 +755,22 @@
 struct Epi5w {
   const Params* p;
   DEVI void operator()(int row, int col, f32x4 v) const {
-    const float w0 = p->w0[col];
-#pragma unroll
-    for (int i = 0; i < 4; ++i) p->EW[(size_t)(row + i) * 1024 + col] = (bfu)f2bf(0.6065306597126334f * sigmoid_(w0 + v[i]));
+    const float4 w0 = *(const float4*)(p->w0 + col);
+    const float k = 0.6065306597126334f;
+    uint2 o;
+    o.x = pkbf(k * sigmoid_(w0.x + v[0]), k * sigmoid_(w0.y + v[1]));
+    o.y = pkbf(k * sigmoid_(w0.z + v[2]), k * sigmoid_(w0.w + v[3]));
+    *(uint2*)(p->EW + (size_t)row * 1024 + col) = o;
   }
 };
 struct Epi5a {
   const Params* p;
   DEVI void operator()(int row, int col, f32x4 v) const {
-    const float a0 = p->a0[col];
-#pragma unroll
-    for (int i = 0; i < 4; ++i) p->AA[(size_t)(row + i) * 1024 + col] = (bfu)f2bf(sigmoid_(a0 + v[i]));
+    const float4 a0 = *(const float4*)(p->a0 + col);
+    uint2 o;
+    o.x = pkbf(sigmoid_(a0.x + v[0]), sigmoid_(a0.y + v[1]));
+    o.y = pkbf(sigmoid_(a0.z + v[2]), sigmoid_(a0.w + v[3]));
+    *(uint2*)(p->AA + (size_t)row * 1024 + col) = o;
   }
 };
 DEVI void phase5(const Params& p, char* smem, int bid, int nb) {
@@ -732,17 +787,6 @@
       gemm_tile(smem, al, p.A2T, 64, 64, (j >> 3) * 128, (j & 7) * 128, epi);
     }
   }
-}
-
-DEVI void unpack4(uint2 v, float* f) {
-  f[0] = __uint_as_float(v.x << 16); f[1] = __uint_as_float(v.x & 0xffff0000u);
-  f[2] = __uint_as_float(v.y << 16); f[3] = __uint_as_float(v.y & 0xffff0000u);
-}
-DEVI uint2 pack4(const float* f) {
-  uint2 r;
-  r.x = pkbf(f[0], f[1]);
-  r.y = pkbf(f[2], f[3]);
-  return r;
 }
 
 DEVI void scanx_item(const Params& p, char* smem, int item) {
@@ -877,87 +921,95 @@
   r.y = pkbf(a[2], a[3]);
   return r;
 }
-constexpr int SCH = 4;
+constexpr int SCH = 6;
 constexpr int SROW = 136;
 constexpr int SARR = 16 * SROW;
 constexpr int SOFF_GT = 5 * SARR;
 constexpr int SOFF_MR = SOFF_GT + 512;
 constexpr int SOFF_G15 = SOFF_MR + 1024;
 constexpr int SIMG = SOFF_G15 + 256;
+#define SCANS_LD5(P, I, O)                       \
+    P##a##I = *(const uint4*)(p.AA + (O));       \
+    P##r##I = *(const uint4*)(p.R + (O));        \
+    P##e##I = *(const uint4*)(p.EW + (O));       \
+    P##k##I = *(const uint4*)(p.K1 + (O));       \
+    P##v##I = *(const uint4*)(p.V1 + (O));
 #define SCANS_ISSUE(P, SC)                                                                           \
   {                                                                                                  \
-    const size_t tokbase_ = ((size_t)b * SEQ + (size_t)(SC) * SCH * 16) * 1024 + h * 64;            \
-    const size_t o0_ = tokbase_ + (size_t)(cl0 * 16 + row0) * 1024 + c80 * 8;                        \
-    const size_t o1_ = tokbase_ + (size_t)((cl0 + 2) * 16 + row0) * 1024 + c80 * 8;                  \
-    P##a0 = *(const uint4*)(p.AA + o0_);                                                             \
-    P##r0 = *(const uint4*)(p.R + o0_);                                                              \
-    P##e0 = *(const uint4*)(p.EW + o0_);                                                             \
-    P##k0 = *(const uint4*)(p.K1 + o0_);                                                             \
-    P##v0 = *(const uint4*)(p.V1 + o0_);                                                             \
-    P##a1 = *(const uint4*)(p.AA + o1_);                                                             \
-    P##r1 = *(const uint4*)(p.R + o1_);                                                              \
-    P##e1 = *(const uint4*)(p.EW + o1_);                                                             \
-    P##k1 = *(const uint4*)(p.K1 + o1_);                                                             \
-    P##v1 = *(const uint4*)(p.V1 + o1_);                                                             \
-    const size_t it0_ = (size_t)((SC) * SCH) * 32 + b * 16 + h;                                      \
-    const char* ga_ = (const char*)(p.GT + (it0_ + (size_t)(tid >> 5) * 32) * 256 + (tid & 31) * 8); \
-    const char* gb_ = (const char*)(p.G15 + (it0_ + (size_t)(t2 >> 4) * 32) * 64 + (t2 & 15) * 4);   \
-    P##gm = *(const uint4*)(tid < 128 ? ga_ : gb_);                                                  \
-    P##mr = *(const uint4*)(p.MRT + (it0_ + (size_t)(tid >> 6) * 32) * 512 + (tid & 63) * 8);        \
-  }
+    const size_t hb_ = ((size_t)b * SEQ) * 1024 + h * 64 + c80 * 8;                                  \
+    const int tk0_ = (SC) * SCH * 16 + cl0 * 16 + row0;                                              \
+    const int tk1_ = tk0_ + 32, tk2_ = tk0_ + 64;                                                    \
+    SCANS_LD5(P, 0, hb_ + (size_t)(tk0_ < SEQ ? tk0_ : SEQ - 1) * 1024)                              \
+    SCANS_LD5(P, 1, hb_ + (size_t)(tk1_ < SEQ ? tk1_ : SEQ - 1) * 1024)                              \
+    SCANS_LD5(P, 2, hb_ + (size_t)(tk2_ < SEQ ? tk2_ : SEQ - 1) * 1024)                              \
+    const int c0_ = (SC) * SCH;                                                                      \
+    const size_t ib_ = (size_t)b * 16 + h;                                                           \
+    const int tg_ = tid < 192 ? tid : 191;                                                           \
+    const int cg_ = c0_ + (tg_ >> 5);                                                                \
+    P##gm = *(const uint4*)(p.GT + ((size_t)(cg_ < SEQ / 16 ? cg_ : SEQ / 16 - 1) * 32 + ib_) * 256 + (tg_ & 31) * 8);  \
+    const int t5_ = tid < 96 ? tid : 95;                                                             \
+    const int c5_ = c0_ + (t5_ >> 4);                                                                \
+    P##g5 = *(const uint4*)(p.G15 + ((size_t)(c5_ < SEQ / 16 ? c5_ : SEQ / 16 - 1) * 32 + ib_) * 64 + (t5_ & 15) * 4);  \
+    const int cm_ = c0_ + (tid >> 6);                                                                \
+    P##mr = *(const uint4*)(p.MRT + ((size_t)(cm_ < SEQ / 16 ? cm_ : SEQ / 16 - 1) * 32 + ib_) * 512 + (tid & 63) * 8); \
+    const int tm_ = 256 + (tid & 127);                                                               \
+    const int cs_ = c0_ + (tm_ >> 6);                                                                \
+    P##ms = *(const uint4*)(p.MRT + ((size_t)(cs_ < SEQ / 16 ? cs_ : SEQ / 16 - 1) * 32 + ib_) * 512 + (tm_ & 63) * 8); \
+  }
+#define SCANS_ST5(P, I, B)                                                                           \
+    *(uint2*)(B) = uint2{P##a##I.x, P##a##I.y};  *(uint2*)((B) + 8) = uint2{P##a##I.z, P##a##I.w};   \
+    *(uint2*)((B) + SARR) = uint2{P##r##I.x, P##r##I.y};  *(uint2*)((B) + SARR + 8) = uint2{P##r##I.z, P##r##I.w};   \
+    *(uint2*)((B) + 2 * SARR) = uint2{P##e##I.x, P##e##I.y};  *(uint2*)((B) + 2 * SARR + 8) = uint2{P##e##I.z, P##e##I.w};   \
+    *(uint2*)((B) + 3 * SARR) = uint2{P##k##I.x, P##k##I.y};  *(uint2*)((B) + 3 * SARR + 8) = uint2{P##k##I.z, P##k##I.w};   \
+    *(uint2*)((B) + 4 * SARR) = uint2{P##v##I.x, P##v##I.y};  *(uint2*)((B) + 4 * SARR + 8) = uint2{P##v##I.z, P##v##I.w};
 #define SCANS_COMMIT(P)                                                                              \
   {                                                                                                  \
     char* b0_ = smem + cl0 * SIMG + row0 * SROW + c80 * 16;                                          \
-    char* b1_ = b0_ + 2 * SIMG;                                                                      \
-    *(uint2*)(b0_) = uint2{P##a0.x, P##a0.y};  *(uint2*)(b0_ + 8) = uint2{P##a0.z, P##a0.w};          \
-    *(uint2*)(b0_ + SARR) = uint2{P##r0.x, P##r0.y};  *(uint2*)(b0_ + SARR + 8) = uint2{P##r0.z, P##r0.w};          \
-    *(uint2*)(b0_ + 2 * SARR) = uint2{P##e0.x, P##e0.y};  *(uint2*)(b0_ + 2 * SARR + 8) = uint2{P##e0.z, P##e0.w};  \
-    *(uint2*)(b0_ + 3 * SARR) = uint2{P##k0.x, P##k0.y};  *(uint2*)(b0_ + 3 * SARR + 8) = uint2{P##k0.z, P##k0.w};  \
-    *(uint2*)(b0_ + 4 * SARR) = uint2{P##v0.x, P##v0.y};  *(uint2*)(b0_ + 4 * SARR + 8) = uint2{P##v0.z, P##v0.w};  \
-    *(uint2*)(b1_) = uint2{P##a1.x, P##a1.y};  *(uint2*)(b1_ + 8) = uint2{P##a1.z, P##a1.w};          \
-    *(uint2*)(b1_ + SARR) = uint2{P##r1.x, P##r1.y};  *(uint2*)(b1_ + SARR + 8) = uint2{P##r1.z, P##r1.w};          \
-    *(uint2*)(b1_ + 2 * SARR) = uint2{P##e1.x, P##e1.y};  *(uint2*)(b1_ + 2 * SARR + 8) = uint2{P##e1.z, P##e1.w};  \
-    *(uint2*)(b1_ + 3 * SARR) = uint2{P##k1.x, P##k1.y};  *(uint2*)(b1_ + 3 * SARR + 8) = uint2{P##k1.z, P##k1.w};  \
-    *(uint2*)(b1_ + 4 * SARR) = uint2{P##v1.x, P##v1.y};  *(uint2*)(b1_ + 4 * SARR + 8) = uint2{P##v1.z, P##v1.w};  \
-    if (tid < 128) {                                                                                 \
-      *(uint4*)(smem + (tid >> 5) * SIMG + SOFF_GT + (tid & 31) * 16) = P##gm;                       \
-    } else if (tid < 192) {                                                                          \
-      *(uint4*)(smem + (t2 >> 4) * SIMG + SOFF_G15 + (t2 & 15) * 16) = P##gm;                        \
+    SCANS_ST5(P, 0, b0_)                                                                             \
+    SCANS_ST5(P, 1, b0_ + 2 * SIMG)                                                                  \
+    SCANS_ST5(P, 2, b0_ + 4 * SIMG)                                                                  \
+    if (tid < 192) *(uint4*)(smem + (tid >> 5) * SIMG + SOFF_GT + (tid & 31) * 16) = P##gm;          \
+    if (tid < 96) *(uint4*)(smem + (tid >> 4) * SIMG + SOFF_G15 + (tid & 15) * 16) = P##g5;          \
+    *(uint4*)(smem + (tid >> 6) * SIMG + SOFF_MR + (tid & 63) * 16) = P##mr;                         \
+    if (tid < 128) *(uint4*)(smem + ((256 + tid) >> 6) * SIMG + SOFF_MR + (tid & 63) * 16) = P##ms;  \
+  }
+#define SCANS_COMPUTE(SCI)                                                                           \
+  _Pragma("unroll 1") for (int cl = 0; cl < SCH && (SCI) * SCH + cl < SEQ / 16; ++cl) {             \
+    const char* img = smem + cl * SIMG;                                                              \
+        \
+    const uint2 vb = *(const uint2*)(img + 4 * SARR + vrow * SROW + vcol * 2);                       \
+    const uint2 gt = *(const uint2*)(img + SOFF_GT + (q * 16 + 4 * g) * 2);                          \
+    const char* wp = img + q * SROW + (4 * g) * 2;                                                   \
+    const uint2 w00 = *(const uint2*)(wp), w01 = *(const uint2*)(wp + 32);                           \
+    const uint2 w10 = *(const uint2*)(wp + 64), w11 = *(const uint2*)(wp + 96);                      \
+    const uint2 r00 = *(const uint2*)(wp + SARR), r01 = *(const uint2*)(wp + SARR + 32);             \
+    const uint2 r10 = *(const uint2*)(wp + SARR + 64), r11 = *(const uint2*)(wp + SARR + 96);        \
+    const uint4 mr = *(const uint4*)(img + SOFF_MR + (q * 32 + g * 8) * 2);                          \
+    uint2 bk0[4], bk1[4];                                                                            \
+    float4 g15[4];                                                                                   \
+    _Pragma("unroll") for (int n = 0; n < 4; ++n) {                                                  \
+      const int ch = 16 * n + q;                                                                     \
+      const char* bp = img + 2 * SARR + (ch >> 2) * SROW + ((ch & 3) * 16 + 4 * g) * 2;              \
+      bk0[n] = *(const uint2*)(bp);                                                                  \
+      bk1[n] = *(const uint2*)(bp + SARR);                                                           \
+      g15[n] = *(const float4*)(img + SOFF_G15 + (16 * n + 4 * g) * 4);                              \
     }                                                                                                \
-    *(uint4*)(smem + (tid >> 6) * SIMG + SOFF_MR + (tid & 63) * 16) = P##mr;                         \
-  }
-#define SCANS_COMPUTE(SCI)                                                                           \
-  _Pragma("unroll 1") for (int cl = 0; cl < SCH; ++cl) {                                             \
-    const char* img = smem + cl * SIMG;                                                              \
+    __builtin_amdgcn_sched_barrier(0);                                                               \
     const bf16x8 sB0 = mk8(packacc(acc[0]), packacc(acc[1]));                                        \
     const bf16x8 sB1 = mk8(packacc(acc[2]), packacc(acc[3]));                                        \
-    const uint2 vb = *(const uint2*)(img + 4 * SARR + vrow * SROW + vcol * 2);                       \
-    const uint2 gt = *(const uint2*)(img + SOFF_GT + (q * 16 + 4 * g) * 2);                          \
     f32x4 Z = {0.f, 0.f, 0.f, 0.f};                                                                  \
     Z = __builtin_amdgcn_mfma_f32_16x16x32_bf16(mk8(gt, zero2), mk8(vb, zero2), Z, 0, 0, 0);         \
     f32x4 Y = {0.f, 0.f, 0.f, 0.f};                                                                  \
-    {                                                                                                \
-      const char* wp = img + q * SROW + (4 * g) * 2;                                                 \
-      const bf16x8 wf0 = mk8(*(const uint2*)(wp), *(const uint2*)(wp + 32));                         \
-      const bf16x8 rf0 = mk8(*(const uint2*)(wp + SARR), *(const uint2*)(wp + SARR + 32));           \
-      const bf16x8 wf1 = mk8(*(const uint2*)(wp + 64), *(const uint2*)(wp + 96));                    \
-      const bf16x8 rf1 = mk8(*(const uint2*)(wp + SARR + 64), *(const uint2*)(wp + SARR + 96));      \
-      Z = __builtin_amdgcn_mfma_f32_16x16x32_bf16(wf0, sB0, Z, 0, 0, 0);                             \
-      Y = __builtin_amdgcn_mfma_f32_16x16x32_bf16(rf0, sB0, Y, 0, 0, 0);                             \
-      Z = __builtin_amdgcn_mfma_f32_16x16x32_bf16(wf1, sB1, Z, 0, 0, 0);                             \
-      Y = __builtin_amdgcn_mfma_f32_16x16x32_bf16(rf1, sB1, Y, 0, 0, 0);                             \
-    }                                                                                                \
+    Z = __builtin_amdgcn_mfma_f32_16x16x32_bf16(mk8(w00, w01), sB0, Z, 0, 0, 0);                     \
+    Y = __builtin_amdgcn_mfma_f32_16x16x32_bf16(mk8(r00, r01), sB0, Y, 0, 0, 0);                     \
+    Z = __builtin_amdgcn_mfma_f32_16x16x32_bf16(mk8(w10, w11), sB1, Z, 0, 0, 0);                     \
+    Y = __builtin_amdgcn_mfma_f32_16x16x32_bf16(mk8(r10, r11), sB1, Y, 0, 0, 0);                     \
     const bf16x8 zvB = mk8(packacc(Z), vb);                                                          \
-    const uint4 mr = *(const uint4*)(img + SOFF_MR + (q * 32 + g * 8) * 2);                          \
     Y = __builtin_amdgcn_mfma_f32_16x16x32_bf16(__builtin_bit_cast(bf16x8, mr), zvB, Y, 0, 0, 0);    \
     _Pragma("unroll") for (int n = 0; n < 4; ++n) {                                                  \
-      const int ch = 16 * n + q;                                                                     \
-      const char* bp = img + 2 * SARR + (ch >> 2) * SROW + ((ch & 3) * 16 + 4 * g) * 2;              \
-      const bf16x8 bkf = mk8(*(const uint2*)(bp), *(const uint2*)(bp + SARR));                       \
-      const float4 g15 = *(const float4*)(img + SOFF_G15 + (16 * n + 4 * g) * 4);                    \
       f32x4 scv = acc[n];                                                                            \
-      scv[0] *= g15.x; scv[1] *= g15.y; scv[2] *= g15.z; scv[3] *= g15.w;                            \
-      acc[n] = __builtin_amdgcn_mfma_f32_16x16x32_bf16(bkf, zvB, scv, 0, 0, 0);                      \
+      scv[0] *= g15[n].x; scv[1] *= g15[n].y; scv[2] *= g15[n].z; scv[3] *= g15[n].w;                \
+      acc[n] = __builtin_amdgcn_mfma_f32_16x16x32_bf16(mk8(bk0[n], bk1[n]), zvB, scv, 0, 0, 0);      \
     }                                                                                                \
     const int c = (SCI) * SCH + cl;                                                                  \
     _Pragma("unroll") for (int e = 0; e < 4; ++e)                                                    \
@@ -974,8 +1026,8 @@
   const int tid = threadIdx.x;
   const int t2 = (tid - 128) & 63;
   const int cl0 = tid >> 7, row0 = (tid >> 3) & 15, c80 = tid & 7;
-  uint4 Aa0, Aa1, Ar0, Ar1, Ae0, Ae1, Ak0, Ak1, Av0, Av1, Agm, Amr;
-  constexpr int NSC = SEQ / 16 / SCH;
+  uint4 Aa0, Aa1, Aa2, Ar0, Ar1, Ar2, Ae0, Ae1, Ae2, Ak0, Ak1, Ak2, Av0, Av1, Av2, Agm, Ag5, Amr, Ams;
+  constexpr int NSC = (SEQ / 16 + SCH - 1) / SCH;
   const int vrow = vs * 4 + (q >> 2), vcol = (q & 3) * 16 + 4 * g;
   SCANS_ISSUE(A, 0);
   SCANS_COMMIT(A);
@@ -1016,11 +1068,10 @@
 struct Epi7 {
   const Params* p;
   DEVI void operator()(int row, int col, f32x4 v) const {
-#pragma unroll
-    for (int i = 0; i < 4; ++i) {
-      const size_t idx = (size_t)(row + i) * 1024 + col;
-      p->out[idx] = p->out[idx] + v[i];
-    }
+    float4* dst = (float4*)(p->out + (size_t)row * 1024 + col);
+    float4 o = *dst;
+    o.x += v[0]; o.y += v[1]; o.z += v[2]; o.w += v[3];
+    *dst = o;
   }
 };
 DEVI void phase7(const Params& p, char* smem, int bid, int nb) {
```

Result: faster. 3.981 ms (-2.3%).
